# Kernel tuning notes

Measured on AMD Instinct MI355X. Metric: run time of the kernel, lower is better.

The kernel has to match this reference:

```python
"""Hybrid diffusion / flow-matching backbone: 4 interleaved layers over latent tokens plus an un-noised context prefix.

Inputs:
  x      (BATCH, SEQ, D_MODEL)     noisy latent tokens on a grid of width GRID_W (row = t // GRID_W, col = t % GRID_W)
  c      (BATCH, D_MODEL)          per-sample conditioning vector (timestep embedding + pooled condition)
  ctx    (BATCH, CTX_LEN, D_MODEL) context tokens (no grid, no position)
  c_ctx  (D_MODEL,)                learned conditioning vector for context tokens
  plus all per-layer weights.
Output:
  (BATCH, SEQ, D_MODEL) latent stream after the final RMSNorm.

Layer i uses token mixer (i mod 3): 0 = short gated convolution, 1 = grouped-query attention with
qk-RMSNorm and 2-D axial rotary, 2 = multi-head latent attention with a decoupled 2-D rotary key.
Every layer is followed by a SwiGLU FFN. All sub-layers: pre-RMSNorm + adaLN shift/scale/gate.
Context and latent tokens share every layer weight; context reads only context, latents read
context + latents (one softmax over [context keys ; latent keys]).
"""
import jax, jax.numpy as jnp
from jax import lax

D_MODEL = 1024
BATCH = 8
SEQ = 2048
DEPTH = 4

GRID_W = 64
CTX_LEN = 256
N_MIXERS = 3
Q_BLOCK = 128
ROPE_THETA = 10000.0
EPS = 1e-6
N_MOD = 6
FFN_HIDDEN = -(-(8 * D_MODEL) // (3 * 256)) * 256
CONV_WIDTH = 3
GQA_HEAD_DIM = 128
GQA_HEADS = D_MODEL // GQA_HEAD_DIM
GQA_KV_HEADS = max(GQA_HEADS // 4, 1)
GQA_GROUP = GQA_HEADS // GQA_KV_HEADS
GQA_SCALE = GQA_HEAD_DIM ** -0.5
MLA_HEADS = D_MODEL // 128
MLA_NOPE = 128
MLA_ROPE = 64
MLA_V = 128
MLA_KV_RANK = D_MODEL // 4
MLA_Q_RANK = 3 * MLA_KV_RANK
MLA_SCALE = (MLA_NOPE + MLA_ROPE) ** -0.5
N_A = (DEPTH + 2) // 3
N_B = (DEPTH + 1) // 3
N_C = DEPTH // 3


def rmsnorm(x, g):
    x32 = x.astype(jnp.float32)
    y = x32 * lax.rsqrt(jnp.mean(x32 * x32, axis=-1, keepdims=True) + EPS)
    return (y * g.astype(jnp.float32)).astype(x.dtype)


def modulation(cond_act, w, b):
    m = cond_act @ w + b
    return jnp.split(m[:, None, :], N_MOD, axis=-1)


def modulate(x, g, shift, scale):
    return rmsnorm(x, g) * (1 + scale) + shift


def swiglu(h, w1, w3, w2):
    return (jax.nn.silu(h @ w1) * (h @ w3)) @ w2


def axial_angles(rows, cols, rot_dim):
    n = rot_dim // 4
    freqs = ROPE_THETA ** (-jnp.arange(n, dtype=jnp.float32) / n)
    return jnp.concatenate([rows[:, None] * freqs, cols[:, None] * freqs], axis=-1)


def apply_rope(x, ang):
    half = ang.shape[-1]
    shape = (1, ang.shape[0]) + (1,) * (x.ndim - 3) + (half,)
    cos = jnp.cos(ang).reshape(shape)
    sin = jnp.sin(ang).reshape(shape)
    x32 = x.astype(jnp.float32)
    x1, x2 = x32[..., :half], x32[..., half:]
    return jnp.concatenate([x1 * cos - x2 * sin, x1 * sin + x2 * cos], axis=-1).astype(x.dtype)


def attend(q, k, v, scale):
    s = jnp.einsum('bqkgd,btkd->bkgqt', q, k, preferred_element_type=jnp.float32) * scale
    p = jax.nn.softmax(s, axis=-1).astype(v.dtype)
    return jnp.einsum('bkgqt,btkd->bqkgd', p, v)


def blocked_attend(q, k, v, scale):
    B, S = q.shape[0], q.shape[1]
    nb = S // Q_BLOCK
    qb = jnp.moveaxis(q.reshape((B, nb, Q_BLOCK) + q.shape[2:]), 1, 0)
    out = lax.map(lambda qq: attend(qq, k, v, scale), qb)
    out = jnp.moveaxis(out, 0, 1)
    return out.reshape((B, S) + out.shape[3:])


def short_conv_mixer(h, w_in, conv_w, w_out):
    S = h.shape[1]
    b_gate, c_gate, xv = jnp.split(h @ w_in, 3, axis=-1)
    pad = CONV_WIDTH // 2
    u = jnp.pad(c_gate * xv, ((0, 0), (pad, pad), (0, 0)))
    z = u[:, 0:S] * conv_w[0]
    for k in range(1, CONV_WIDTH):
        z = z + u[:, k:k + S] * conv_w[k]
    return (b_gate * z) @ w_out


def gqa_mixer(h_ctx, h_lat, wq, wk, wv, q_norm_g, k_norm_g, wo, ang, ctx_out):
    def proj(h):
        B, S, _ = h.shape
        q = (h @ wq).reshape(B, S, GQA_KV_HEADS, GQA_GROUP, GQA_HEAD_DIM)
        k = (h @ wk).reshape(B, S, GQA_KV_HEADS, GQA_HEAD_DIM)
        v = (h @ wv).reshape(B, S, GQA_KV_HEADS, GQA_HEAD_DIM)
        return rmsnorm(q, q_norm_g), rmsnorm(k, k_norm_g), v
    q_c, k_c, v_c = proj(h_ctx)
    q_l, k_l, v_l = proj(h_lat)
    q_l = apply_rope(q_l, ang)
    k_l = apply_rope(k_l, ang)
    k_all = jnp.concatenate([k_c, k_l], axis=1)
    v_all = jnp.concatenate([v_c, v_l], axis=1)
    B, S = h_lat.shape[0], h_lat.shape[1]
    y_l = blocked_attend(q_l, k_all, v_all, GQA_SCALE).reshape(B, S, GQA_HEADS * GQA_HEAD_DIM) @ wo
    y_c = None
    if ctx_out:
        L = h_ctx.shape[1]
        y_c = attend(q_c, k_c, v_c, GQA_SCALE).reshape(B, L, GQA_HEADS * GQA_HEAD_DIM) @ wo
    return y_c, y_l


def mla_project(h, w_dq, q_norm_g, w_uq, w_dkv, kv_norm_g, w_ukv, ang):
    B, S, _ = h.shape
    cq = rmsnorm(h @ w_dq, q_norm_g)
    q = (cq @ w_uq).reshape(B, S, MLA_HEADS, MLA_NOPE + MLA_ROPE)
    q_nope, q_pe = q[..., :MLA_NOPE], q[..., MLA_NOPE:]
    ckv_pe = h @ w_dkv
    ckv = rmsnorm(ckv_pe[..., :MLA_KV_RANK], kv_norm_g)
    k_pe = ckv_pe[..., None, MLA_KV_RANK:]
    kv = (ckv @ w_ukv).reshape(B, S, MLA_HEADS, MLA_NOPE + MLA_V)
    k_nope, v = kv[..., :MLA_NOPE], kv[..., MLA_NOPE:]
    if ang is not None:
        q_pe = apply_rope(q_pe, ang)
        k_pe = apply_rope(k_pe, ang)
    q = jnp.concatenate([q_nope, q_pe], axis=-1)[:, :, :, None, :]
    k = jnp.concatenate([k_nope, jnp.broadcast_to(k_pe, (B, S, MLA_HEADS, MLA_ROPE))], axis=-1)
    return q, k, v


def mla_mixer(h_ctx, h_lat, w_dq, q_norm_g, w_uq, w_dkv, kv_norm_g, w_ukv, wo, ang, ctx_out):
    q_c, k_c, v_c = mla_project(h_ctx, w_dq, q_norm_g, w_uq, w_dkv, kv_norm_g, w_ukv, None)
    q_l, k_l, v_l = mla_project(h_lat, w_dq, q_norm_g, w_uq, w_dkv, kv_norm_g, w_ukv, ang)
    k_all = jnp.concatenate([k_c, k_l], axis=1)
    v_all = jnp.concatenate([v_c, v_l], axis=1)
    B, S = h_lat.shape[0], h_lat.shape[1]
    y_l = blocked_attend(q_l, k_all, v_all, MLA_SCALE).reshape(B, S, MLA_HEADS * MLA_V) @ wo
    y_c = None
    if ctx_out:
        L = h_ctx.shape[1]
        y_c = attend(q_c, k_c, v_c, MLA_SCALE).reshape(B, L, MLA_HEADS * MLA_V) @ wo
    return y_c, y_l


def setup_inputs(seed: int = 0) -> dict:
    key = jax.random.key(seed)
    ks = iter(jax.random.split(key, 40))
    D = D_MODEL
    f32 = jnp.float32

    def w(shape, fan_in, mult=1.0):
        return jax.random.normal(next(ks), shape, f32) * (mult * fan_in ** -0.5)

    def gain(shape):
        return 1.0 + 0.02 * jax.random.normal(next(ks), shape, f32)

    return {
        'x': jax.random.normal(next(ks), (BATCH, SEQ, D), f32),
        'c': jax.random.normal(next(ks), (BATCH, D), f32),
        'ctx': jax.random.normal(next(ks), (BATCH, CTX_LEN, D), f32),
        'c_ctx': jax.random.normal(next(ks), (D,), f32),
        'ada_w': w((DEPTH, D, N_MOD * D), D, 0.5),
        'ada_b': 0.02 * jax.random.normal(next(ks), (DEPTH, N_MOD * D), f32),
        'norm1_g': gain((DEPTH, D)),
        'norm2_g': gain((DEPTH, D)),
        'ffn_w1': w((DEPTH, D, FFN_HIDDEN), D),
        'ffn_w3': w((DEPTH, D, FFN_HIDDEN), D),
        'ffn_w2': w((DEPTH, FFN_HIDDEN, D), FFN_HIDDEN),
        'conv_w_in': w((N_A, D, 3 * D), D),
        'conv_w': w((N_A, CONV_WIDTH, D), CONV_WIDTH),
        'conv_w_out': w((N_A, D, D), D),
        'gqa_wq': w((N_B, D, GQA_HEADS * GQA_HEAD_DIM), D),
        'gqa_wk': w((N_B, D, GQA_KV_HEADS * GQA_HEAD_DIM), D),
        'gqa_wv': w((N_B, D, GQA_KV_HEADS * GQA_HEAD_DIM), D),
        'gqa_q_norm': gain((N_B, GQA_HEAD_DIM)),
        'gqa_k_norm': gain((N_B, GQA_HEAD_DIM)),
        'gqa_wo': w((N_B, GQA_HEADS * GQA_HEAD_DIM, D), GQA_HEADS * GQA_HEAD_DIM),
        'mla_w_dq': w((N_C, D, MLA_Q_RANK), D),
        'mla_q_norm': gain((N_C, MLA_Q_RANK)),
        'mla_w_uq': w((N_C, MLA_Q_RANK, MLA_HEADS * (MLA_NOPE + MLA_ROPE)), MLA_Q_RANK),
        'mla_w_dkv': w((N_C, D, MLA_KV_RANK + MLA_ROPE), D),
        'mla_kv_norm': gain((N_C, MLA_KV_RANK)),
        'mla_w_ukv': w((N_C, MLA_KV_RANK, MLA_HEADS * (MLA_NOPE + MLA_V)), MLA_KV_RANK),
        'mla_wo': w((N_C, MLA_HEADS * MLA_V, D), MLA_HEADS * MLA_V),
        'final_g': gain((D,)),
    }


def reference(x, c, ctx, c_ctx, ada_w, ada_b, norm1_g, norm2_g, ffn_w1, ffn_w3, ffn_w2,
              conv_w_in, conv_w, conv_w_out,
              gqa_wq, gqa_wk, gqa_wv, gqa_q_norm, gqa_k_norm, gqa_wo,
              mla_w_dq, mla_q_norm, mla_w_uq, mla_w_dkv, mla_kv_norm, mla_w_ukv, mla_wo,
              final_g):
    S = x.shape[1]
    ROWS = S // GRID_W
    rows = jnp.repeat(jnp.arange(ROWS, dtype=jnp.float32), GRID_W)
    cols = jnp.tile(jnp.arange(GRID_W, dtype=jnp.float32), ROWS)
    ang_gqa = axial_angles(rows, cols, GQA_HEAD_DIM)
    ang_mla = axial_angles(rows, cols, MLA_ROPE)

    cond_lat = jax.nn.silu(c)
    cond_ctx = jax.nn.silu(c_ctx)[None]

    for i in range(DEPTH):
        kind = i % N_MIXERS
        j = i // N_MIXERS
        ctx_out = i < DEPTH - 1
        sh1, sc1, g1, sh2, sc2, g2 = modulation(cond_lat, ada_w[i], ada_b[i])
        csh1, csc1, cg1, csh2, csc2, cg2 = modulation(cond_ctx, ada_w[i], ada_b[i])

        h_lat = modulate(x, norm1_g[i], sh1, sc1)
        h_ctx = modulate(ctx, norm1_g[i], csh1, csc1) if (ctx_out or kind != 0) else None

        if kind == 0:
            y_lat = short_conv_mixer(h_lat, conv_w_in[j], conv_w[j], conv_w_out[j])
            y_ctx = short_conv_mixer(h_ctx, conv_w_in[j], conv_w[j], conv_w_out[j]) if ctx_out else None
        elif kind == 1:
            y_ctx, y_lat = gqa_mixer(h_ctx, h_lat, gqa_wq[j], gqa_wk[j], gqa_wv[j],
                                     gqa_q_norm[j], gqa_k_norm[j], gqa_wo[j], ang_gqa, ctx_out)
        else:
            y_ctx, y_lat = mla_mixer(h_ctx, h_lat, mla_w_dq[j], mla_q_norm[j], mla_w_uq[j],
                                     mla_w_dkv[j], mla_kv_norm[j], mla_w_ukv[j], mla_wo[j],
                                     ang_mla, ctx_out)

        x = x + g1 * y_lat
        x = x + g2 * swiglu(modulate(x, norm2_g[i], sh2, sc2), ffn_w1[i], ffn_w3[i], ffn_w2[i])
        if ctx_out:
            ctx = ctx + cg1 * y_ctx
            ctx = ctx + cg2 * swiglu(modulate(ctx, norm2_g[i], csh2, csc2), ffn_w1[i], ffn_w3[i], ffn_w2[i])

    return rmsnorm(x, final_g)
```

## Files before the change

kernel.hip:

```cpp
#include <hip/hip_runtime.h>
#include <hip/hip_cooperative_groups.h>
#include <cstdio>
#include <cstdint>
namespace cg = cooperative_groups;

#define LAS __attribute__((address_space(3)))
typedef unsigned short bf16_t;
typedef short bf16x8 __attribute__((ext_vector_type(8)));
typedef short s16x4 __attribute__((ext_vector_type(4)));
typedef float f32x4 __attribute__((ext_vector_type(4)));
typedef float f32x16 __attribute__((ext_vector_type(16)));
typedef unsigned u32x4 __attribute__((ext_vector_type(4)));
typedef unsigned u32x2 __attribute__((ext_vector_type(2)));
#define DI __device__ __forceinline__

constexpr int NB = 8, SEQ = 2048, DM = 1024, CTXL = 256, RPB = SEQ + CTXL  , T = NB * RPB  ;
constexpr int FF = 2816, NMOD = 6 * DM;
constexpr float EPS = 1e-6f;
constexpr int NTHREADS = 512, NWAVES = 8;

constexpr size_t AL(size_t x) { return (x + 255) / 256 * 256; }
constexpr size_t WS_XC = 0;
constexpr size_t WS_MOD = WS_XC + AL((size_t)NB * CTXL * DM * 4);
constexpr size_t WS_RGC = WS_MOD + AL((size_t)4 * 9 * NMOD * 4);
constexpr size_t WS_RGS = WS_RGC + AL((size_t)SEQ * 64 * 4);
constexpr size_t WS_RMC = WS_RGS + AL((size_t)SEQ * 64 * 4);
constexpr size_t WS_RMS = WS_RMC + AL((size_t)SEQ * 32 * 4);
constexpr size_t WS_H = WS_RMS + AL((size_t)SEQ * 32 * 4);
constexpr size_t WS_BUF1 = WS_H + AL((size_t)T * DM * 2);
constexpr size_t WS_ACT = WS_BUF1 + AL((size_t)T * 2048 * 2);
constexpr size_t WS_CQ = WS_ACT + AL((size_t)T * FF * 2);
constexpr size_t WS_CKV = WS_CQ + AL((size_t)T * 768 * 2);
constexpr size_t WS_KPE = WS_CKV + AL((size_t)T * 256 * 2);
constexpr size_t WS_WUP = WS_KPE + AL((size_t)T * 64 * 2);
constexpr size_t SZ_WUP = (size_t)2 * FF * DM * 2;
constexpr size_t WS_WDN = WS_WUP + 4 * SZ_WUP;
constexpr size_t SZ_WDN = (size_t)DM * FF * 2;
constexpr size_t WS_WCI = WS_WDN + 4 * SZ_WDN;
constexpr size_t SZ_WCI = (size_t)3072 * DM * 2;
constexpr size_t WS_WCO = WS_WCI + 2 * SZ_WCI;
constexpr size_t SZ_WSQ = (size_t)DM * DM * 2;
constexpr size_t WS_WQKV = WS_WCO + 2 * SZ_WSQ;
constexpr size_t WS_WGO = WS_WQKV + (size_t)1536 * DM * 2;
constexpr size_t WS_WD = WS_WGO + SZ_WSQ;
constexpr size_t WS_WUQ = WS_WD + (size_t)1280 * DM * 2;
constexpr size_t WS_WUKV = WS_WUQ + (size_t)1536 * 768 * 2;
constexpr size_t WS_WMO = WS_WUKV + (size_t)2048 * 256 * 2;
constexpr size_t WS_SS = WS_WMO + SZ_WSQ;
constexpr size_t WS_SHWI = WS_SS + AL((size_t)10 * T * 4);
constexpr size_t WS_SHWU = WS_SHWI + AL((size_t)4 * 9 * 3072 * 4);
constexpr size_t WS_CTL = WS_SHWU + AL((size_t)4 * 9 * 5632 * 4);
constexpr size_t CTL_BYTES = 16384;
constexpr size_t WS_END = WS_CTL + CTL_BYTES;
static_assert((size_t)T * (1536 + 768 + 256) * 2 <= (size_t)T * FF * 2, "QM | CQ | CKV fit in the FFN hidden buffer");
constexpr size_t WS_XS = WS_CQ;
static_assert(WS_CKV == WS_CQ + (size_t)T * 768 * 2 && WS_KPE == WS_CKV + (size_t)T * 256 * 2, "CQ|CKV contiguous = XS");
static_assert(WS_END <= (size_t)400 * 1000 * 1000, "workspace budget");

constexpr int LDS_BYTES = 131072 + 4096 + 4096;

struct Params { const float* in[28]; float* out; unsigned char* ws; };

DI unsigned f2bf(float f) { unsigned u = __float_as_uint(f); return (u + 0x7fffu + ((u >> 16) & 1u)) >> 16; }
DI unsigned pk2(float lo, float hi) { return f2bf(lo) | (f2bf(hi) << 16); }
DI float bf2f(unsigned short b) { return __uint_as_float(((unsigned)b) << 16); }
DI float bflo(unsigned w) { return __uint_as_float(w << 16); }
DI float bfhi(unsigned w) { return __uint_as_float(w & 0xffff0000u); }
DI unsigned cvt_pk_bf16(float lo, float hi) { unsigned r; asm volatile("v_cvt_pk_bf16_f32 %0, %1, %2" : "=v"(r) : "v"(lo), "v"(hi)); return r; }
DI float wave_sum(float v) {
#pragma unroll
    for (int o = 1; o < 64; o <<= 1) v += __shfl_xor(v, o);
    return v;
}
DI int otid() { int t = threadIdx.x; asm volatile("" : "+v"(t)); return t; }
#define LDS_WAIT() asm volatile("s_waitcnt lgkmcnt(0)" ::: "memory")

namespace pg8 {
constexpr int BM = 256, BK = 64, HALF = 128, HTB = HALF * BK * 2, STAGE_BYTES = 8 * HTB, NXCD = 8, WGM = 8;
DI int lds_byte(int r, int c) { const int st = (r >> 4) * 2 + (c >> 5), rr = r & 15, cc = c & 31, ob = rr * 64 + cc * 2; return st * 1024 + (ob ^ (((ob >> 9) & 1) << 5)); }
DI void stage_rc(int b, int& R, int& C) { const int st = b / 1024, sb = b % 1024, swz = sb ^ (((sb >> 9) & 1) << 5); R = (st >> 1) * 16 + swz / 64; C = (st & 1) * 32 + (swz % 64) / 2; }
DI int perm32(int rho) { const int n = rho >> 4, i = rho & 15; return 8 * (i >> 2) + 4 * n + (i & 3); }

struct Unit { int pm, pn, k0, nt, part; };
struct Gemm { const bf16_t* A; const bf16_t* Bt; int lda, K; };

struct Sched {
    int nM, nN, nwg, G, c, latonly, ntk, skew, split;
    DI void init(int latonly_, int N, int G_, int c_, int K_ = DM, int skew_ = 0, int split_ = 0) { latonly = latonly_; nM = latonly_ ? 64 : 72; nN = N / BM; nwg = nM * nN; G = G_; c = c_; ntk = K_ / BK; skew = skew_; split = split_; }
    DI bool next(int i, Unit& u) const {
        long L = (long)i * G + c;
        if (split) {
            if (L >= 256 + 128) return false;
            if (L < 256) { int wgid = (int)L; { const int q = 256 / NXCD, xcd = wgid % NXCD, off = wgid / NXCD; wgid = xcd * q + off; }
                const int nig = WGM * 4, gid = wgid / nig, fm = gid * WGM; const int pm = fm + ((wgid % nig) % WGM); u.pn = (wgid % nig) / WGM;
                u.pm = (pm >> 3) * 9 + 1 + (pm & 7); u.k0 = 0; u.nt = ntk; u.part = 0; }
            else { const int idx = (int)L - 256, tile = idx >> 2, seg = idx & 3; u.pm = (tile >> 2) * 9; u.pn = tile & 3; u.part = 1 + seg;
                if (ntk == 44) { u.k0 = (seg >> 1) * 22 + (seg & 1) * 12; u.nt = (seg & 1) ? 10 : 12; } else { u.k0 = seg * 4; u.nt = 4; } }
            return true;
        }
        if (skew && G == 256) {
            if (c < 128) { if (i > 0) return false; L = c; } else L = c + 128 * i; }
        if (L >= nwg) return false;
        u.k0 = 0; u.nt = ntk; u.part = 0;
        int wgid = (int)L; { const int q = nwg / NXCD, r = nwg % NXCD, xcd = wgid % NXCD, off = wgid / NXCD; wgid = (xcd < r ? xcd * (q + 1) : r * (q + 1) + (xcd - r) * q) + off; }
        const int nig = WGM * nN, gid = wgid / nig, fm = gid * WGM, gsz = (nM - fm) < WGM ? (nM - fm) : WGM;
        int pm = fm + ((wgid % nig) % gsz); u.pn = (wgid % nig) / gsz;
        u.pm = latonly ? (pm >> 3) * 9 + 1 + (pm & 7) : pm; return true;
    }
    DI void a_ready(const Unit&) const {}
    DI void done(const Unit&) const {}
};

template <class Epi, class SchedT>
DI void gemm_phase(LAS unsigned char* lds, const Gemm g, const SchedT& S, const Epi& E) {
    const int tid = otid(), wid = __builtin_amdgcn_readfirstlane(tid >> 6), lane = tid & 63, wr = wid >> 2, wc = wid & 3, fr = lane & 15, fq = lane >> 4;
    const int K = g.K, lda = g.lda;
    unsigned voffA[2], voffB[2];
#pragma unroll
    for (int i = 0; i < 2; ++i) { int R, C; stage_rc(tid * 16 + i * 8192, R, C); const int Rb = Epi::PERM ? ((R & ~31) + perm32(R & 31)) : R;
        voffA[i] = (unsigned)(R * lda + C) * 2u; voffB[i] = (unsigned)(Rb * K + C) * 2u; }
    const size_t kstep = (size_t)(BK * 2);
    const size_t hstepA = (size_t)HALF * lda * 2, hstepB = (size_t)HALF * K * 2;
    const size_t tstepA = 2 * hstepA, tstepB = 2 * hstepB;
    const unsigned ldsw = (unsigned)wid * 1024u;
    const int aoff = lds_byte(wr * 64 + fr, fq * 8), boff = lds_byte(wc * 32 + fr, fq * 8);
#define PG8_SA(b, h) (((b) * 2 + (h)) * HTB)
#define PG8_SB(b, h) ((4 + (b) * 2 + (h)) * HTB)
#define PG8_STAGE(bufoff, gbase, voff) do { _Pragma("unroll") for (int _i = 0; _i < 2; ++_i) \
        __builtin_amdgcn_global_load_lds((const unsigned*)((const char*)(gbase) + (voff)[_i]), (LAS unsigned*)(lds + (bufoff) + ldsw + _i * 8192), 16, 0, 0); } while (0)
#define PG8_LDA(dst, b, h) do { _Pragma("unroll") for (int m = 0; m < 4; ++m) _Pragma("unroll") for (int k = 0; k < 2; ++k) dst[m][k] = *(const LAS bf16x8*)(lds + PG8_SA(b, h) + aoff + m * 2048 + k * 1024); } while (0)
#define PG8_LDB(dst, b, h) do { _Pragma("unroll") for (int n = 0; n < 2; ++n) _Pragma("unroll") for (int k = 0; k < 2; ++k) dst[n][k] = *(const LAS bf16x8*)(lds + PG8_SB(b, h) + boff + n * 2048 + k * 1024); } while (0)
#define PG8_MMA(ai, bj, At, Bt) do { __builtin_amdgcn_s_setprio(1); _Pragma("unroll") for (int m = 0; m < 4; ++m) _Pragma("unroll") for (int n = 0; n < 2; ++n) _Pragma("unroll") for (int k = 0; k < 2; ++k) \
        acc[ai][bj][m][n] = __builtin_amdgcn_mfma_f32_16x16x32_bf16(Bt[n][k], At[m][k], acc[ai][bj][m][n], 0, 0, 0); __builtin_amdgcn_s_setprio(0); } while (0)
#define PG8_WAIT_V(n) asm volatile("s_waitcnt vmcnt(" #n ")" ::: "memory")
#define PG8_WAIT_L(n) asm volatile("s_waitcnt lgkmcnt(" #n ")" ::: "memory")
#define PG8_BAR __builtin_amdgcn_s_barrier()
#define PG8_SCHED __builtin_amdgcn_sched_barrier(0)
    Unit cur, nxt; int ui = 0;
    if (!S.next(0, cur)) return;
    f32x4 acc[2][2][4][2];
#pragma unroll
    for (int a = 0; a < 2; ++a)
#pragma unroll
        for (int b = 0; b < 2; ++b)
#pragma unroll
            for (int m = 0; m < 4; ++m)
#pragma unroll
                for (int n = 0; n < 2; ++n) acc[a][b][m][n] = (f32x4){0.f, 0.f, 0.f, 0.f};
    bf16x8 At[4][2], B0[2][2], B1[2][2];
    const char* cA = (const char*)g.A + (size_t)cur.pm * tstepA + (size_t)cur.k0 * kstep; const char* cB = (const char*)g.Bt + (size_t)cur.pn * tstepB + (size_t)cur.k0 * kstep;
    S.a_ready(cur);
    PG8_STAGE(PG8_SB(0, 0), cB, voffB); PG8_STAGE(PG8_SB(0, 1), cB + hstepB, voffB); PG8_STAGE(PG8_SA(0, 0), cA, voffA); PG8_STAGE(PG8_SA(0, 1), cA + hstepA, voffA);
    if (wr == 1) PG8_BAR;
    PG8_WAIT_V(2); PG8_BAR;
    PG8_STAGE(PG8_SB(1, 0), cB + kstep, voffB); PG8_STAGE(PG8_SA(1, 0), cA + kstep, voffA); PG8_STAGE(PG8_SB(1, 1), cB + hstepB + kstep, voffB);
    PG8_WAIT_V(6); PG8_BAR;
    for (;;) {
        const bool has_next = S.next(ui + 1, nxt);
        const char* nA = has_next ? (const char*)g.A + (size_t)nxt.pm * tstepA + (size_t)nxt.k0 * kstep : cA; const char* nB = has_next ? (const char*)g.Bt + (size_t)nxt.pn * tstepB + (size_t)nxt.k0 * kstep : cB;
        const int nt = cur.nt;
        for (int t = 0; t < nt; t += 2) {
            const bool last = (t == nt - 2);
            const char* a1 = cA + (size_t)(t + 1) * kstep;
            const char* a2 = last ? nA : cA + (size_t)(t + 2) * kstep; const char* b2 = last ? nB : cB + (size_t)(t + 2) * kstep;
            const char* a3 = a2 + kstep; const char* b3 = b2 + kstep;
            if (last && has_next) S.a_ready(nxt);
            PG8_LDB(B0, 0, 0); PG8_LDB(B1, 0, 1); PG8_SCHED; PG8_LDA(At, 0, 0); PG8_STAGE(PG8_SA(1, 1), a1 + hstepA, voffA);
            PG8_WAIT_V(8); PG8_WAIT_L(0); PG8_BAR; PG8_MMA(0, 0, At, B0); PG8_MMA(0, 1, At, B1); PG8_BAR; PG8_SCHED;
            PG8_LDA(At, 0, 1); PG8_STAGE(PG8_SB(0, 0), b2, voffB); PG8_STAGE(PG8_SB(0, 1), b2 + hstepB, voffB); PG8_STAGE(PG8_SA(0, 0), a2, voffA);
            PG8_WAIT_V(8); PG8_WAIT_L(0); PG8_BAR; PG8_MMA(1, 0, At, B0); PG8_MMA(1, 1, At, B1); PG8_BAR; PG8_SCHED;
            PG8_LDB(B0, 1, 0); PG8_LDB(B1, 1, 1); PG8_SCHED; PG8_LDA(At, 1, 0); PG8_STAGE(PG8_SA(0, 1), a2 + hstepA, voffA);
            PG8_WAIT_V(8); PG8_WAIT_L(0); PG8_BAR; PG8_MMA(0, 0, At, B0); PG8_MMA(0, 1, At, B1); PG8_BAR; PG8_SCHED;
            PG8_LDA(At, 1, 1); PG8_STAGE(PG8_SB(1, 0), b3, voffB); PG8_STAGE(PG8_SB(1, 1), b3 + hstepB, voffB); PG8_STAGE(PG8_SA(1, 0), a3, voffA);
            PG8_WAIT_V(8); PG8_WAIT_L(0); PG8_BAR; PG8_MMA(1, 0, At, B0); PG8_MMA(1, 1, At, B1); PG8_BAR; PG8_SCHED;
        }
        if (wr == 0) PG8_BAR;
        E(acc, cur, wr, wc, fr, fq); S.done(cur);
        if (!has_next) break;
#pragma unroll
        for (int a = 0; a < 2; ++a)
#pragma unroll
            for (int b = 0; b < 2; ++b)
#pragma unroll
                for (int m = 0; m < 4; ++m)
#pragma unroll
                    for (int n = 0; n < 2; ++n) acc[a][b][m][n] = (f32x4){0.f, 0.f, 0.f, 0.f};
        cur = nxt; cA = nA; cB = nB; ++ui;
        if (wr == 1) PG8_BAR;
    }
    PG8_WAIT_V(0);
    PG8_BAR;
#undef PG8_SA
#undef PG8_SB
#undef PG8_STAGE
#undef PG8_LDA
#undef PG8_LDB
#undef PG8_MMA
#undef PG8_WAIT_V
#undef PG8_WAIT_L
#undef PG8_BAR
#undef PG8_SCHED
}

enum { EK_CONVIN = 0, EK_RESID = 1, EK_BF16 = 2, EK_SWIGLU = 3, EK_F32 = 4, EK_MLAQ = 5, EK_MLAD = 6, EK_QKV = 7 };
typedef f32x4 AccT[2][2][4][2];

template <int KIND> struct Epi {
    static constexpr bool PERM = (KIND != EK_RESID && KIND != EK_F32);
    bf16_t* O; int ldc;
    float* Cf;
    const float* srcL; const float* srcC; float* dstL; float* dstC; const float* gate;
    const float* cosT; const float* sinT;
    float inv_n;
    LAS unsigned char* xlds;
    float* slab;
    bf16_t* O2; bf16_t* O3; const float* g1; const float* g2; float* ssa; float* ssb;
    const float* ss; const float* shw; int shwN;
    const float* gnext; const float* scnext; float* ssnext; bf16_t* XS;

    DI void coefs(int mi, int row0, int colbase, int nstep, float (&rs)[2][4], f32x4 (&sw)[2][2]) const {
        const float in_ = inv_n > 0.f ? inv_n : (1.f / DM);
#pragma unroll
        for (int ai = 0; ai < 2; ++ai)
#pragma unroll
            for (int m = 0; m < 4; ++m) rs[ai][m] = ss ? 1.0f / sqrtf(ss[row0 + ai * HALF + m * 16] * in_ + EPS) : 1.f;
#pragma unroll
        for (int bj = 0; bj < 2; ++bj)
#pragma unroll
            for (int n = 0; n < 2; ++n) sw[bj][n] = shw ? *(const f32x4*)(shw + (size_t)mi * shwN + colbase + bj * HALF + n * nstep) : (f32x4){0.f, 0.f, 0.f, 0.f};
    }

    DI void operator()(const AccT& acc, const Unit& u, int wr, int wc, int fr, int fq) const {
        const int row0 = u.pm * BM + wr * 64 + fr;
        const int mi_ = (u.pm % 9 == 0) ? 8 : u.pm / 9;
        if constexpr (KIND == EK_RESID) {
            const int b = u.pm / 9, tq = u.pm - b * 9, mi = tq == 0 ? 8 : b;
            const size_t rowbase = tq == 0 ? (size_t)b * CTXL : (size_t)b * SEQ + (size_t)(tq - 1) * 256;
            const float* src = tq == 0 ? srcC : srcL; float* dst = tq == 0 ? dstC : dstL;
            const int col0 = u.pn * BM + wc * 32 + 4 * fq;
            if (u.part) {
                float* sp = slab + (size_t)((b * 4 + u.pn) * 4 + (u.part - 1)) * 65536 + (size_t)(wr * 64 + fr) * 256 + wc * 32 + 4 * fq;
#pragma unroll
                for (int ai = 0; ai < 2; ++ai)
#pragma unroll
                    for (int m = 0; m < 4; ++m)
#pragma unroll
                        for (int bj = 0; bj < 2; ++bj)
#pragma unroll
                            for (int n = 0; n < 2; ++n) *(f32x4*)(sp + (ai * HALF + m * 16) * 256 + bj * HALF + n * 16) = acc[ai][bj][m][n];
                return;
            }
            f32x4 gv[2][2], gsv[2][2]; const bool fuse = gnext != nullptr;
#pragma unroll
            for (int bj = 0; bj < 2; ++bj)
#pragma unroll
                for (int n = 0; n < 2; ++n) { gv[bj][n] = *(const f32x4*)(gate + (size_t)mi * NMOD + col0 + bj * HALF + n * 16);
                    if (fuse) { const f32x4 g4 = *(const f32x4*)(gnext + col0 + bj * HALF + n * 16), s4 = *(const f32x4*)(scnext + (size_t)mi * NMOD + col0 + bj * HALF + n * 16); gsv[bj][n] = g4 * (s4 + 1.0f); }
                    else gsv[bj][n] = (f32x4){0.f, 0.f, 0.f, 0.f}; }
            float sq[2][4];
#pragma unroll
            for (int ai = 0; ai < 2; ++ai)
#pragma unroll
                for (int mh = 0; mh < 2; ++mh) {
                    f32x4 xv[2][2][2];
#pragma unroll
                    for (int mm = 0; mm < 2; ++mm)
#pragma unroll
                        for (int bj = 0; bj < 2; ++bj)
#pragma unroll
                            for (int n = 0; n < 2; ++n) xv[mm][bj][n] = *(const f32x4*)(src + (rowbase + wr * 64 + fr + ai * HALF + (2 * mh + mm) * 16) * DM + col0 + bj * HALF + n * 16);
#pragma unroll
                    for (int mm = 0; mm < 2; ++mm) { const int m = 2 * mh + mm; const size_t off = (rowbase + wr * 64 + fr + ai * HALF + m * 16) * DM + col0; float sacc = 0.f;
                        bf16_t* xsp = XS + (size_t)(row0 + ai * HALF + m * 16) * DM + col0;
#pragma unroll
                        for (int bj = 0; bj < 2; ++bj)
#pragma unroll
                            for (int n = 0; n < 2; ++n) { const size_t o = off + bj * HALF + n * 16;
                                const f32x4 xn = xv[mm][bj][n] + gv[bj][n] * acc[ai][bj][m][n];
                                *(f32x4*)(dst + o) = xn;
                                if (fuse) { sacc += (xn.x * xn.x + xn.y * xn.y) + (xn.z * xn.z + xn.w * xn.w); const f32x4 xs = xn * gsv[bj][n];
                                    u32x2 w2; w2.x = cvt_pk_bf16(xs.x, xs.y); w2.y = cvt_pk_bf16(xs.z, xs.w); *(u32x2*)(xsp + bj * HALF + n * 16) = w2; } }
                        sq[ai][m] = sacc; }
                }
            if (fuse) {
#pragma unroll
                for (int ai = 0; ai < 2; ++ai)
#pragma unroll
                    for (int m = 0; m < 4; ++m) { float t = sq[ai][m]; t += __shfl_xor(t, 16); t += __shfl_xor(t, 32);
                        if (fq == 0) atomicAdd(ssnext + row0 + ai * HALF + m * 16, t); }
            }
        } else if constexpr (KIND == EK_F32) {
            const int col0 = u.pn * BM + wc * 32 + 4 * fq;
            float rs[2][4]; f32x4 sw[2][2]; coefs(mi_, row0, col0, 16, rs, sw);
#pragma unroll
            for (int ai = 0; ai < 2; ++ai)
#pragma unroll
                for (int m = 0; m < 4; ++m) { float* rowp = Cf + (size_t)(row0 + ai * HALF + m * 16) * ldc + col0;
#pragma unroll
                    for (int bj = 0; bj < 2; ++bj)
#pragma unroll
                        for (int n = 0; n < 2; ++n) *(f32x4*)(rowp + bj * HALF + n * 16) = acc[ai][bj][m][n] * rs[ai][m] + sw[bj][n]; }
        } else if constexpr (KIND == EK_BF16) {
            const int col0 = u.pn * BM + wc * 32 + 8 * fq;
            float rs[2][4]; f32x4 sw[2][2]; coefs(mi_, row0, col0, 4, rs, sw);
#pragma unroll
            for (int ai = 0; ai < 2; ++ai)
#pragma unroll
                for (int m = 0; m < 4; ++m) { bf16_t* rowp = O + (size_t)(row0 + ai * HALF + m * 16) * ldc + col0;
#pragma unroll
                    for (int bj = 0; bj < 2; ++bj) { const f32x4 v0 = acc[ai][bj][m][0] * rs[ai][m] + sw[bj][0], v1 = acc[ai][bj][m][1] * rs[ai][m] + sw[bj][1];
                        u32x4 w; w.x = cvt_pk_bf16(v0[0], v0[1]); w.y = cvt_pk_bf16(v0[2], v0[3]); w.z = cvt_pk_bf16(v1[0], v1[1]); w.w = cvt_pk_bf16(v1[2], v1[3]);
                        *(u32x4*)(rowp + bj * HALF) = w; } }
        } else if constexpr (KIND == EK_CONVIN) {
            float rs[2][4]; f32x4 sw[2][2]; coefs(mi_, row0, u.pn * BM + wc * 32 + 8 * fq, 4, rs, sw);
            if (u.pn < 4) {
                const int col0 = u.pn * BM + wc * 32 + 8 * fq;
#pragma unroll
                for (int ai = 0; ai < 2; ++ai)
#pragma unroll
                    for (int m = 0; m < 4; ++m) { bf16_t* rowp = O + (size_t)(row0 + ai * HALF + m * 16) * 2048 + col0;
#pragma unroll
                        for (int bj = 0; bj < 2; ++bj) { const f32x4 v0 = acc[ai][bj][m][0] * rs[ai][m] + sw[bj][0], v1 = acc[ai][bj][m][1] * rs[ai][m] + sw[bj][1];
                            u32x4 w; w.x = cvt_pk_bf16(v0[0], v0[1]); w.y = cvt_pk_bf16(v0[2], v0[3]); w.z = cvt_pk_bf16(v1[0], v1[1]); w.w = cvt_pk_bf16(v1[2], v1[3]);
                            *(u32x4*)(rowp + bj * HALF) = w; } }
            } else {
                const int col0 = 1024 + (u.pn - 4) * HALF + wc * 32 + 8 * fq;
#pragma unroll
                for (int ai = 0; ai < 2; ++ai)
#pragma unroll
                    for (int m = 0; m < 4; ++m) { bf16_t* rowp = O + (size_t)(row0 + ai * HALF + m * 16) * 2048 + col0;
                        const f32x4 v0 = (acc[ai][0][m][0] * rs[ai][m] + sw[0][0]) * (acc[ai][1][m][0] * rs[ai][m] + sw[1][0]);
                        const f32x4 v1 = (acc[ai][0][m][1] * rs[ai][m] + sw[0][1]) * (acc[ai][1][m][1] * rs[ai][m] + sw[1][1]);
                        u32x4 w; w.x = cvt_pk_bf16(v0[0], v0[1]); w.y = cvt_pk_bf16(v0[2], v0[3]); w.z = cvt_pk_bf16(v1[0], v1[1]); w.w = cvt_pk_bf16(v1[2], v1[3]);
                        *(u32x4*)rowp = w; }
            }
        } else if constexpr (KIND == EK_SWIGLU) {
            const int col0 = u.pn * HALF + wc * 32 + 8 * fq;
            float rs[2][4]; f32x4 sw[2][2]; coefs(mi_, row0, u.pn * BM + wc * 32 + 8 * fq, 4, rs, sw);
#pragma unroll
            for (int ai = 0; ai < 2; ++ai)
#pragma unroll
                for (int m = 0; m < 4; ++m) { bf16_t* rowp = O + (size_t)(row0 + ai * HALF + m * 16) * FF + col0;
                    f32x4 v[2];
#pragma unroll
                    for (int n = 0; n < 2; ++n) { const f32x4 a = acc[ai][0][m][n] * rs[ai][m] + sw[0][n], bb = acc[ai][1][m][n] * rs[ai][m] + sw[1][n];
                        const f32x4 t = a * (-1.4426950408889634f); f32x4 e;
                        e.x = __builtin_amdgcn_exp2f(t.x); e.y = __builtin_amdgcn_exp2f(t.y); e.z = __builtin_amdgcn_exp2f(t.z); e.w = __builtin_amdgcn_exp2f(t.w);
                        const f32x4 d = e + 1.0f; f32x4 r;
                        r.x = __builtin_amdgcn_rcpf(d.x); r.y = __builtin_amdgcn_rcpf(d.y); r.z = __builtin_amdgcn_rcpf(d.z); r.w = __builtin_amdgcn_rcpf(d.w);
                        v[n] = (a * bb) * r; }
                    u32x4 w; w.x = cvt_pk_bf16(v[0][0], v[0][1]); w.y = cvt_pk_bf16(v[0][2], v[0][3]); w.z = cvt_pk_bf16(v[1][0], v[1][1]); w.w = cvt_pk_bf16(v[1][2], v[1][3]);
                    *(u32x4*)rowp = w; }
        } else if constexpr (KIND == EK_QKV) {
            float rs[2][4]; f32x4 sw[2][2]; coefs(mi_, row0, u.pn * BM + wc * 32 + 8 * fq, 4, rs, sw);
            LAS float* xch = (LAS float*)xlds;
            const int wid8 = wr * 4 + wc;
            f32x4 v[2][4][2][2];
#pragma unroll
            for (int ai = 0; ai < 2; ++ai)
#pragma unroll
                for (int m = 0; m < 4; ++m) { float sacc = 0.f;
#pragma unroll
                    for (int bj = 0; bj < 2; ++bj)
#pragma unroll
                        for (int n = 0; n < 2; ++n) { const f32x4 t = acc[ai][bj][m][n] * rs[ai][m] + sw[bj][n]; v[ai][m][bj][n] = t; sacc += (t.x * t.x + t.y * t.y) + (t.z * t.z + t.w * t.w); }
                    sacc += __shfl_xor(sacc, 16); sacc += __shfl_xor(sacc, 32);
                    if (fq == 0) xch[wid8 * 128 + (ai * 4 + m) * 16 + fr] = sacc; }
            asm volatile("s_waitcnt lgkmcnt(0)" ::: "memory"); __builtin_amdgcn_s_barrier(); asm volatile("" ::: "memory");
            if (u.pn < 5) {
                const int hd = 2 * u.pn + (wc >> 1), dd = 32 * (wc & 1) + 8 * fq;
                const float* gg = (u.pn < 4 ? g1 : g2);
                f32x4 ga[2][2];
#pragma unroll
                for (int bj = 0; bj < 2; ++bj)
#pragma unroll
                    for (int n = 0; n < 2; ++n) ga[bj][n] = *(const f32x4*)(gg + bj * 64 + dd + 4 * n);
                const int tq = u.pm % 9; const bool lat = tq != 0;
#pragma unroll
                for (int ai = 0; ai < 2; ++ai)
#pragma unroll
                    for (int m = 0; m < 4; ++m) { const int slot = (ai * 4 + m) * 16 + fr, lrow = wr * 64 + fr + ai * HALF + m * 16;
                        const float tot = xch[wid8 * 128 + slot] + xch[(wid8 ^ 1) * 128 + slot];
                        const float rn = 1.0f / sqrtf(tot * (1.f / 128.f) + EPS);
                        bf16_t* rowp = O + (size_t)(u.pm * BM + lrow) * 1536 + hd * 128 + dd;
                        f32x4 o1[2], o2[2];
#pragma unroll
                        for (int n = 0; n < 2; ++n) { const f32x4 y1 = v[ai][m][0][n] * rn * ga[0][n], y2 = v[ai][m][1][n] * rn * ga[1][n];
                            if (lat) { const int pos = (tq - 1) * 256 + lrow; const f32x4 cv = *(const f32x4*)(cosT + pos * 64 + dd + 4 * n), sv = *(const f32x4*)(sinT + pos * 64 + dd + 4 * n);
                                o1[n] = y1 * cv - y2 * sv; o2[n] = y1 * sv + y2 * cv; }
                            else { o1[n] = y1; o2[n] = y2; } }
                        u32x4 w; w.x = cvt_pk_bf16(o1[0][0], o1[0][1]); w.y = cvt_pk_bf16(o1[0][2], o1[0][3]); w.z = cvt_pk_bf16(o1[1][0], o1[1][1]); w.w = cvt_pk_bf16(o1[1][2], o1[1][3]);
                        *(u32x4*)rowp = w;
                        w.x = cvt_pk_bf16(o2[0][0], o2[0][1]); w.y = cvt_pk_bf16(o2[0][2], o2[0][3]); w.z = cvt_pk_bf16(o2[1][0], o2[1][1]); w.w = cvt_pk_bf16(o2[1][2], o2[1][3]);
                        *(u32x4*)(rowp + 64) = w; }
            } else {
                const int col0 = u.pn * BM + wc * 32 + 8 * fq;
#pragma unroll
                for (int ai = 0; ai < 2; ++ai)
#pragma unroll
                    for (int m = 0; m < 4; ++m) { bf16_t* rowp = O + (size_t)(row0 + ai * HALF + m * 16) * 1536 + col0;
#pragma unroll
                        for (int bj = 0; bj < 2; ++bj) { const f32x4 v0 = v[ai][m][bj][0], v1 = v[ai][m][bj][1];
                            u32x4 w; w.x = cvt_pk_bf16(v0[0], v0[1]); w.y = cvt_pk_bf16(v0[2], v0[3]); w.z = cvt_pk_bf16(v1[0], v1[1]); w.w = cvt_pk_bf16(v1[2], v1[3]);
                            *(u32x4*)(rowp + bj * HALF) = w; } }
            }
            asm volatile("s_waitcnt lgkmcnt(0)" ::: "memory"); __builtin_amdgcn_s_barrier(); asm volatile("" ::: "memory");
        } else if constexpr (KIND == EK_MLAD) {
            float rs[2][4]; f32x4 sw[2][2]; coefs(mi_, row0, u.pn * BM + wc * 32 + 8 * fq, 4, rs, sw);
            if (u.pn < 4) {
                const bool isq = u.pn < 3;
                bf16_t* base = isq ? O : O2; const int ld = isq ? 768 : 256; const int cbase = (isq ? u.pn * BM : 0) + wc * 32 + 8 * fq;
                const float* gg = (isq ? g1 : g2) + cbase; float* ssp = isq ? ssa : ssb;
                f32x4 gvv[2][2];
#pragma unroll
                for (int bj = 0; bj < 2; ++bj)
#pragma unroll
                    for (int n = 0; n < 2; ++n) gvv[bj][n] = *(const f32x4*)(gg + bj * HALF + 4 * n);
#pragma unroll
                for (int ai = 0; ai < 2; ++ai)
#pragma unroll
                    for (int m = 0; m < 4; ++m) { const int row = row0 + ai * HALF + m * 16; float sacc = 0.f;
#pragma unroll
                        for (int bj = 0; bj < 2; ++bj) { const f32x4 v0 = acc[ai][bj][m][0] * rs[ai][m] + sw[bj][0], v1 = acc[ai][bj][m][1] * rs[ai][m] + sw[bj][1];
                            sacc += ((v0.x * v0.x + v0.y * v0.y) + (v0.z * v0.z + v0.w * v0.w)) + ((v1.x * v1.x + v1.y * v1.y) + (v1.z * v1.z + v1.w * v1.w));
                            const f32x4 o0 = v0 * gvv[bj][0], o1 = v1 * gvv[bj][1];
                            u32x4 w; w.x = cvt_pk_bf16(o0[0], o0[1]); w.y = cvt_pk_bf16(o0[2], o0[3]); w.z = cvt_pk_bf16(o1[0], o1[1]); w.w = cvt_pk_bf16(o1[2], o1[3]);
                            *(u32x4*)(base + (size_t)row * ld + cbase + bj * HALF) = w; }
                        sacc += __shfl_xor(sacc, 16); sacc += __shfl_xor(sacc, 32);
                        if (fq == 0) atomicAdd(ssp + row, sacc); }
            } else if (wc == 0) {
                const int tq = u.pm % 9; const bool lat = tq != 0;
#pragma unroll
                for (int ai = 0; ai < 2; ++ai)
#pragma unroll
                    for (int m = 0; m < 4; ++m) { const int lrow = wr * 64 + fr + ai * HALF + m * 16;
                        bf16_t* rowp = O3 + (size_t)(u.pm * BM + lrow) * 64 + 8 * fq;
                        f32x4 o1[2], o2[2];
#pragma unroll
                        for (int n = 0; n < 2; ++n) { const f32x4 x1 = acc[ai][0][m][n] * rs[ai][m] + sw[0][n], x2 = acc[ai][1][m][n] * rs[ai][m] + sw[1][n];
                            if (lat) { const int pos = (tq - 1) * 256 + lrow; const f32x4 cv = *(const f32x4*)(cosT + pos * 32 + 8 * fq + 4 * n), sv = *(const f32x4*)(sinT + pos * 32 + 8 * fq + 4 * n);
                                o1[n] = x1 * cv - x2 * sv; o2[n] = x1 * sv + x2 * cv; }
                            else { o1[n] = x1; o2[n] = x2; } }
                        u32x4 w; w.x = cvt_pk_bf16(o1[0][0], o1[0][1]); w.y = cvt_pk_bf16(o1[0][2], o1[0][3]); w.z = cvt_pk_bf16(o1[1][0], o1[1][1]); w.w = cvt_pk_bf16(o1[1][2], o1[1][3]);
                        *(u32x4*)rowp = w;
                        w.x = cvt_pk_bf16(o2[0][0], o2[0][1]); w.y = cvt_pk_bf16(o2[0][2], o2[0][3]); w.z = cvt_pk_bf16(o2[1][0], o2[1][1]); w.w = cvt_pk_bf16(o2[1][2], o2[1][3]);
                        *(u32x4*)(rowp + 32) = w; }
            }
        } else {
            float rs[2][4]; f32x4 sw[2][2]; coefs(mi_, row0, 0, 4, rs, sw);
            if (u.pn < 4) {
#pragma unroll
                for (int ai = 0; ai < 2; ++ai)
#pragma unroll
                    for (int m = 0; m < 4; ++m) { bf16_t* rowp = O + (size_t)(row0 + ai * HALF + m * 16) * 1536 + wc * 32 + 8 * fq;
#pragma unroll
                        for (int bj = 0; bj < 2; ++bj) { const f32x4 v0 = acc[ai][bj][m][0] * rs[ai][m], v1 = acc[ai][bj][m][1] * rs[ai][m];
                            u32x4 w; w.x = cvt_pk_bf16(v0[0], v0[1]); w.y = cvt_pk_bf16(v0[2], v0[3]); w.z = cvt_pk_bf16(v1[0], v1[1]); w.w = cvt_pk_bf16(v1[2], v1[3]);
                            *(u32x4*)(rowp + (2 * u.pn + bj) * 192) = w; } }
            } else {
                const int head = 4 * (u.pn - 4) + wc, j0 = 8 * fq;
                const int tq = u.pm % 9; const bool lat = tq != 0;
#pragma unroll
                for (int ai = 0; ai < 2; ++ai)
#pragma unroll
                    for (int m = 0; m < 4; ++m) { const int lrow = wr * 64 + fr + ai * HALF + m * 16;
                        bf16_t* rowp = O + (size_t)(u.pm * BM + lrow) * 1536 + head * 192 + 128 + j0;
                        f32x4 o1[2], o2[2];
                        if (lat) { const int pos = (tq - 1) * 256 + lrow;
#pragma unroll
                            for (int n = 0; n < 2; ++n) { const f32x4 cv = *(const f32x4*)(cosT + pos * 32 + j0 + 4 * n), sv = *(const f32x4*)(sinT + pos * 32 + j0 + 4 * n);
                                const f32x4 x1 = acc[ai][0][m][n] * rs[ai][m], x2 = acc[ai][1][m][n] * rs[ai][m]; o1[n] = x1 * cv - x2 * sv; o2[n] = x1 * sv + x2 * cv; }
                        } else { o1[0] = acc[ai][0][m][0] * rs[ai][m]; o1[1] = acc[ai][0][m][1] * rs[ai][m]; o2[0] = acc[ai][1][m][0] * rs[ai][m]; o2[1] = acc[ai][1][m][1] * rs[ai][m]; }
                        u32x4 w; w.x = cvt_pk_bf16(o1[0][0], o1[0][1]); w.y = cvt_pk_bf16(o1[0][2], o1[0][3]); w.z = cvt_pk_bf16(o1[1][0], o1[1][1]); w.w = cvt_pk_bf16(o1[1][2], o1[1][3]);
                        *(u32x4*)rowp = w;
                        w.x = cvt_pk_bf16(o2[0][0], o2[0][1]); w.y = cvt_pk_bf16(o2[0][2], o2[0][3]); w.z = cvt_pk_bf16(o2[1][0], o2[1][1]); w.w = cvt_pk_bf16(o2[1][2], o2[1][3]);
                        *(u32x4*)(rowp + 32) = w; }
            }
        }
    }
};
}

namespace att {
constexpr int NW = 8, QBLK = 32, KVBLK = 64;
constexpr float THR = 8.f;
constexpr int SHM_V = KVBLK * 128 * 2;
#define SBAR() __builtin_amdgcn_sched_barrier(0)
DI int crow(int r, int hi) { return (r & 3) + 8 * (r >> 2) + 4 * hi; }
DI unsigned cvtpk(float lo, float hi) { unsigned r; asm volatile("v_cvt_pk_bf16_f32 %0, %1, %2" : "=v"(r) : "v"(lo), "v"(hi)); return r; }
DI bf16x8 ld8(const bf16_t* p) { return *reinterpret_cast<const bf16x8*>(p); }

template <int DQK> struct Sc { static constexpr float SCALE = DQK == 128 ? 0.088388347648318440f : 0.072168783648703220f; };

template <int DQK>
DI void partialSM(f32x16& p0, f32x16& p1, float& m_reg, float& mn, float& alpha) {
  constexpr float SCALE = Sc<DQK>::SCALE;
  constexpr float C = SCALE * 1.4426950408889634f;
  float pmax = p0[0];
#pragma unroll
  for (int r = 1; r < 16; ++r) pmax = fmaxf(pmax, p0[r]);
#pragma unroll
  for (int r = 0; r < 16; ++r) pmax = fmaxf(pmax, p1[r]);
  { auto rr = __builtin_amdgcn_permlane32_swap(__float_as_uint(pmax), __float_as_uint(pmax), false, false);
    pmax = fmaxf(__uint_as_float(rr[0]), __uint_as_float(rr[1])); }
  if (__builtin_expect(__all(pmax - m_reg <= THR / SCALE), 1)) { mn = m_reg; alpha = 1.f; }
  else { mn = fmaxf(m_reg, pmax); alpha = __builtin_amdgcn_exp2f((m_reg - mn) * C); m_reg = mn; }
  float mnC = -mn * C;
#pragma unroll
  for (int r = 0; r < 16; ++r) p0[r] = fmaf(p0[r], C, mnC);
#pragma unroll
  for (int r = 0; r < 16; ++r) p1[r] = fmaf(p1[r], C, mnC);
#pragma unroll
  for (int r = 0; r < 16; ++r) p0[r] = __builtin_amdgcn_exp2f(p0[r]);
}
DI void finishSM(f32x16& p0, f32x16& p1, float alpha, float& l_reg, bf16x8& pa0, bf16x8& pa1, bf16x8& pa2, bf16x8& pa3) {
#pragma unroll
  for (int r = 0; r < 16; ++r) p1[r] = __builtin_amdgcn_exp2f(p1[r]);
  float ps = 0;
#pragma unroll
  for (int r = 0; r < 16; ++r) ps += p0[r];
#pragma unroll
  for (int r = 0; r < 16; ++r) ps += p1[r];
  { auto rr = __builtin_amdgcn_permlane32_swap(__float_as_uint(ps), __float_as_uint(ps), false, false);
    ps = __uint_as_float(rr[0]) + __uint_as_float(rr[1]); }
  l_reg = l_reg * alpha + ps;
#define PK4(P, BASE, OUT) do { unsigned a0 = cvtpk(P[BASE + 0], P[BASE + 1]), a1 = cvtpk(P[BASE + 2], P[BASE + 3]);   \
    unsigned b0 = cvtpk(P[BASE + 4], P[BASE + 5]), b1 = cvtpk(P[BASE + 6], P[BASE + 7]);                              \
    auto r0 = __builtin_amdgcn_permlane32_swap(a0, b0, false, false); auto r1 = __builtin_amdgcn_permlane32_swap(a1, b1, false, false); \
    u32x4 w = {r0[0], r1[0], r0[1], r1[1]}; OUT = *reinterpret_cast<bf16x8*>(&w); } while (0)
  PK4(p0, 0, pa0); PK4(p0, 8, pa1); PK4(p1, 0, pa2); PK4(p1, 8, pa3);
#undef PK4
}
#define KSWZ2(row, colB, RB) ((row) * (RB) + ((colB) ^ (((row) & 7) << 4)))
template <int DQK>
DI void qkt(f32x16& p0, f32x16& p1, const char* Ks, const bf16x8* qr, const char* qx, int r32, int hi) {
  constexpr int RB = DQK * 2;
  p0 = f32x16{}; p1 = f32x16{};
#pragma unroll
  for (int d0 = 0; d0 < DQK / 16; ++d0) { int cb = (d0 * 16 + hi * 8) * 2;
    bf16x8 b0 = *reinterpret_cast<const bf16x8*>(Ks + KSWZ2(r32, cb, RB));
    bf16x8 b1 = *reinterpret_cast<const bf16x8*>(Ks + KSWZ2(32 + r32, cb, RB));
    bf16x8 qf; if (d0 < 8) qf = qr[d0 < 8 ? d0 : 0]; else qf = *reinterpret_cast<const bf16x8*>(qx + (d0 - 8) * 1024);
    p0 = __builtin_amdgcn_mfma_f32_32x32x16_bf16(b0, qf, p0, 0, 0, 0);
    p1 = __builtin_amdgcn_mfma_f32_32x32x16_bf16(b1, qf, p1, 0, 0, 0); }
}
DI int v_st(int k, int c) { const int kk = (k & ~0xC) | ((k & 4) << 1) | ((k & 8) >> 1); return ((kk >> 3) * 4 + (c >> 5)) * 512 + ((kk & 7) * 32 + (c & 31)) * 2; }
DI int v_rd_base(int lane) { return ((lane & 3) << 3) | (((lane >> 2) & 3) << 6) | (((lane >> 4) & 1) << 5) | (((lane >> 5) & 1) << 8); }
constexpr int v_rd_off(int d0, int ks, int half) { return d0 * 512 + ks * 4096 + half * 2048; }
template <int OFF> DI s16x4 tr_read(int vb) {
  s16x4 r; asm volatile("ds_read_b64_tr_b16 %0, %1 offset:%2" : "=&v"(r) : "v"(vb), "i"(OFF) : "memory"); return r;
}
template <int D0> DI void pv_one(f32x16& od, int vb, bf16x8 pa0, bf16x8 pa1, bf16x8 pa2, bf16x8 pa3) {
  const s16x4 l0 = tr_read<v_rd_off(D0, 0, 0)>(vb), h0 = tr_read<v_rd_off(D0, 0, 1)>(vb), l1 = tr_read<v_rd_off(D0, 1, 0)>(vb), h1 = tr_read<v_rd_off(D0, 1, 1)>(vb);
  const s16x4 l2 = tr_read<v_rd_off(D0, 2, 0)>(vb), h2 = tr_read<v_rd_off(D0, 2, 1)>(vb), l3 = tr_read<v_rd_off(D0, 3, 0)>(vb), h3 = tr_read<v_rd_off(D0, 3, 1)>(vb);
  asm volatile("s_waitcnt lgkmcnt(0)" ::: "memory"); SBAR();
#define PK(L, H) (bf16x8){L[0], L[1], L[2], L[3], H[0], H[1], H[2], H[3]}
  od = __builtin_amdgcn_mfma_f32_32x32x16_bf16(pa0, PK(l0, h0), od, 0, 0, 0);
  od = __builtin_amdgcn_mfma_f32_32x32x16_bf16(pa1, PK(l1, h1), od, 0, 0, 0);
  od = __builtin_amdgcn_mfma_f32_32x32x16_bf16(pa2, PK(l2, h2), od, 0, 0, 0);
  od = __builtin_amdgcn_mfma_f32_32x32x16_bf16(pa3, PK(l3, h3), od, 0, 0, 0);
#undef PK
}
DI void pv_d0(f32x16* o, int vb, bf16x8 pa0, bf16x8 pa1, bf16x8 pa2, bf16x8 pa3) {
  pv_one<0>(o[0], vb, pa0, pa1, pa2, pa3); pv_one<1>(o[1], vb, pa0, pa1, pa2, pa3); pv_one<2>(o[2], vb, pa0, pa1, pa2, pa3); pv_one<3>(o[3], vb, pa0, pa1, pa2, pa3);
}

template <int DQK, int LDQ, int LDK, int SDEPTH>
DI void attn_body(const bf16_t* Qb, const bf16_t* Kh, const bf16_t* Vh, const bf16_t* Ph, bf16_t* Ob, int seq, char* lds) {
  constexpr int ND = DQK / 16, KRB = DQK * 2, SHM_K = KVBLK * KRB, LDO = 1024;
  const int tid = otid(), wid = tid >> 6, lane = tid & 63, r32 = lane & 31, hi = lane >> 5;
  char* V_lds = lds; char* K_lds = lds + 2 * SHM_V;
  float* ws = (float*)(lds + 2 * SHM_V + 2 * SHM_K) + wid * 64; float* li_l = ws; float* al_l = ws + 32;
  float m_reg = -1e30f, l_reg = 0; f32x16 o[4] = {}; bf16x8 qr[8];
  const bf16_t* Qw = Qb + (long)(wid * QBLK + r32) * LDQ + hi * 8;
#pragma unroll
  for (int d0 = 0; d0 < 8; ++d0) qr[d0] = __builtin_nontemporal_load(reinterpret_cast<const bf16x8*>(Qw + d0 * 16));
  char* qx = lds + 2 * SHM_V + 2 * SHM_K + NW * 256 + wid * 4096 + lane * 16;
  if constexpr (DQK == 192) {
#pragma unroll
    for (int d0 = 8; d0 < ND; ++d0) *reinterpret_cast<bf16x8*>(qx + (d0 - 8) * 1024) = ld8(Qw + d0 * 16);
    asm volatile("s_waitcnt lgkmcnt(0)" ::: "memory");
  }
  const int sr = tid >> 4, sc = (tid & 15) * 8, vst0 = v_st(sr, sc), vst1 = v_st(32 + sr, sc);
  const int pr = tid >> 3, pc = (tid & 7) * 8;
  const int vb0 = (int)(uintptr_t)V_lds + v_rd_base(lane);
  struct { bf16x8 vs0, vs1, ks0, ks1, ps; } sr_[SDEPTH];
#define SLOAD(i, k0) do { sr_[i].vs0 = ld8(&Vh[(long)((k0) + sr) * LDK + sc]); sr_[i].vs1 = ld8(&Vh[(long)((k0) + 32 + sr) * LDK + sc]); \
    sr_[i].ks0 = ld8(&Kh[(long)((k0) + sr) * LDK + sc]); sr_[i].ks1 = ld8(&Kh[(long)((k0) + 32 + sr) * LDK + sc]);                       \
    if constexpr (DQK == 192) sr_[i].ps = ld8(&Ph[(long)((k0) + pr) * 64 + pc]); } while (0)
#define SWRITE(b, i) do { *(bf16x8*)(V_lds + (b) * SHM_V + vst0) = sr_[i].vs0;          \
    *(bf16x8*)(V_lds + (b) * SHM_V + vst1) = sr_[i].vs1; int kc = sc * 2;               \
    *(bf16x8*)(K_lds + (b) * SHM_K + KSWZ2(sr, kc, KRB)) = sr_[i].ks0;                  \
    *(bf16x8*)(K_lds + (b) * SHM_K + KSWZ2(32 + sr, kc, KRB)) = sr_[i].ks1;             \
    if constexpr (DQK == 192) *(bf16x8*)(K_lds + (b) * SHM_K + KSWZ2(pr, 256 + pc * 2, KRB)) = sr_[i].ps; } while (0)
#define SWAIT() do { if constexpr (SDEPTH == 2) { if constexpr (DQK == 192) asm volatile("s_waitcnt vmcnt(5)" ::: "memory"); else asm volatile("s_waitcnt vmcnt(4)" ::: "memory"); } \
    else asm volatile("s_waitcnt vmcnt(0)" ::: "memory"); } while (0)
#define RESC(a) do { if (__any((a) < 1.f)) { if (hi == 0) al_l[r32] = (a); asm volatile("s_waitcnt lgkmcnt(0)" ::: "memory"); \
    _Pragma("unroll") for (int d = 0; d < 4; ++d) _Pragma("unroll") for (int r = 0; r < 16; ++r) o[d][r] *= al_l[crow(r, hi)]; } } while (0)
  f32x16 pA0, pA1, pB0, pB1; float mnA, mnB, alA, alB; bf16x8 pa0, pa1, pa2, pa3; const int NT = seq / KVBLK;
  constexpr int SE = 0, SO = SDEPTH - 1;
  SLOAD(SE, 0); asm volatile("s_waitcnt vmcnt(0)" ::: "memory"); SWRITE(0, SE); __syncthreads();
  qkt<DQK>(pA0, pA1, K_lds, qr, qx, r32, hi); partialSM<DQK>(pA0, pA1, m_reg, mnA, alA);
  SLOAD(SO, KVBLK); if constexpr (SDEPTH == 2) { if (2 < NT) SLOAD(SE, 2 * KVBLK); }
  SWAIT(); SWRITE(1, SO); __syncthreads();
  for (int j = 1; j + 1 < NT; j += 2) {
    SBAR(); qkt<DQK>(pB0, pB1, K_lds + SHM_K, qr, qx, r32, hi);
    finishSM(pA0, pA1, alA, l_reg, pa0, pa1, pa2, pa3); SBAR();
    SLOAD(SO, (j + SDEPTH) * KVBLK); SBAR();
    pv_d0(o, vb0, pa0, pa1, pa2, pa3); partialSM<DQK>(pB0, pB1, m_reg, mnB, alB);
    __syncthreads(); SWAIT(); SWRITE(0, SE);
    RESC(alB); __syncthreads();
    SBAR(); qkt<DQK>(pA0, pA1, K_lds, qr, qx, r32, hi);
    finishSM(pB0, pB1, alB, l_reg, pa0, pa1, pa2, pa3); SBAR();
    if (SDEPTH == 1 || j + 3 < NT) SLOAD(SE, (j + 1 + SDEPTH) * KVBLK); SBAR();
    pv_d0(o, vb0 + (int)SHM_V, pa0, pa1, pa2, pa3); partialSM<DQK>(pA0, pA1, m_reg, mnA, alA);
    __syncthreads(); SWAIT(); SWRITE(1, SO);
    RESC(alA); __syncthreads();
  }
  SBAR(); qkt<DQK>(pB0, pB1, K_lds + SHM_K, qr, qx, r32, hi);
  finishSM(pA0, pA1, alA, l_reg, pa0, pa1, pa2, pa3); SBAR();
  pv_d0(o, vb0, pa0, pa1, pa2, pa3); partialSM<DQK>(pB0, pB1, m_reg, mnB, alB);
  __syncthreads(); RESC(alB);
  finishSM(pB0, pB1, alB, l_reg, pa0, pa1, pa2, pa3); SBAR();
  pv_d0(o, vb0 + (int)SHM_V, pa0, pa1, pa2, pa3);
  if (hi == 0) li_l[r32] = l_reg; asm volatile("s_waitcnt lgkmcnt(0)" ::: "memory");
  float rli[16];
#pragma unroll
  for (int r = 0; r < 16; ++r) rli[r] = __builtin_amdgcn_rcpf(li_l[crow(r, hi)]);
  bf16_t* Ow = Ob + (long)(wid * QBLK) * LDO;
#pragma unroll
  for (int r = 0; r < 16; ++r) { int orow = crow(r, hi);
#pragma unroll
    for (int d0 = 0; d0 < 4; ++d0) Ow[(long)orow * LDO + d0 * 32 + r32] = (bf16_t)f2bf(o[d0][r] * rli[r]); }
#undef SLOAD
#undef SWRITE
#undef SWAIT
#undef RESC
}
}

DI int wrow(int mode, int p0, int n) {
    if (mode == 0) return p0 + n;
    if (mode == 1) { if (n < 1024) return n; const int s = (n - 1024) >> 10, ch = (n - 1024) & 1023; return 1024 + ((ch >> 7) << 8) + (s << 7) + (ch & 127); }
    if (mode == 2) return ((n >> 7) << 8) + (p0 << 7) + (n & 127);
    if (mode == 5) { const int hd = n >> 7, d = n & 127; return p0 + ((hd >> 1) << 8) + ((d >> 6) << 7) + ((hd & 1) << 6) + (d & 63); }
    if (mode == 4) { if (n < 256) return 768 + n; const int j = n - 256; return 1024 + ((j >> 5) << 7) + (j & 31); }
    const int h = n / 192, d = n - h * 192;
    if (d < 128) return ((h >> 1) << 8) + ((h & 1) << 7) + d;
    const int j = d - 128; return 1024 + ((h >> 2) << 8) + ((j >> 5) << 7) + ((h & 3) << 5) + (j & 31);
}
DI void transpose_item(const float* W, int K, int N, bf16_t* WT, int mode, int p0, LAS float* scr, int item, int lane) {
    const int nblk = N / 32, kb = item / nblk, nb = item - kb * nblk, k0 = 64 * kb, n0 = 32 * nb;
#pragma unroll
    for (int i = 0; i < 32; ++i) { const int kk = 2 * i + (lane >> 5); scr[kk * 33 + (lane & 31)] = __builtin_nontemporal_load(W + (size_t)(k0 + kk) * N + n0 + (lane & 31)); }
    LDS_WAIT(); asm volatile("" ::: "memory");
    const int c = lane & 7;
#pragma unroll
    for (int j = 0; j < 4; ++j) { const int n = (lane >> 3) + 8 * j; const LAS float* s = scr + (8 * c) * 33 + n;
        u32x4 o; o.x = pk2(s[0 * 33], s[1 * 33]); o.y = pk2(s[2 * 33], s[3 * 33]); o.z = pk2(s[4 * 33], s[5 * 33]); o.w = pk2(s[6 * 33], s[7 * 33]);
        *(u32x4*)(WT + (size_t)wrow(mode, p0, n0 + n) * K + k0 + 8 * c) = o; }
    LDS_WAIT(); asm volatile("" ::: "memory");
}

DI void transposes_items(const Params& P, LAS unsigned char* lds, int first, int last, int slot, int nslots, int deferred, int lane) {
    unsigned char* ws = P.ws; const int wave = otid() >> 6;
    LAS float* scr = (LAS float*)(lds + 61440 + wave * 8448);
    constexpr int I_FF = 1408, I_L = 3 * I_FF, I_CI = 1536, I_CO = 512, I_CV = I_CI + I_CO;
    constexpr int N0 = 4 * I_L, N1 = N0 + 2 * I_CV, N2 = N1 + 512 + 128 + 128 + 512, N3 = N2 + 384 + 160 + 576 + 256 + 512;
    static_assert(N3 - N0 - I_CV + 3 * I_L == 17888 && I_L + I_CV == 6272, "item counts");
    for (int d = first + slot; d < last; d += nslots) {
        int it;
        if (!deferred) it = d < I_L ? d : N0 + (d - I_L);
        else it = d < 3 * I_L ? I_L + d : N0 + I_CV + (d - 3 * I_L);
        const float* W; int K, N, mode = 0, p0 = 0, item; bf16_t* WT;
        if (it < N0) { const int l = it / I_L, q = it - l * I_L, wh = q / I_FF; item = q - wh * I_FF;
            if (wh == 0) { W = P.in[8] + (size_t)l * DM * FF; K = DM; N = FF; WT = (bf16_t*)(ws + WS_WUP + l * SZ_WUP); mode = 2; p0 = 0; }
            else if (wh == 1) { W = P.in[9] + (size_t)l * DM * FF; K = DM; N = FF; WT = (bf16_t*)(ws + WS_WUP + l * SZ_WUP); mode = 2; p0 = 1; }
            else { W = P.in[10] + (size_t)l * FF * DM; K = FF; N = DM; WT = (bf16_t*)(ws + WS_WDN + l * SZ_WDN); } }
        else if (it < N1) { const int r = it - N0, j = r / I_CV, q = r - j * I_CV;
            if (q < I_CI) { item = q; W = P.in[11] + (size_t)j * DM * 3072; K = DM; N = 3072; WT = (bf16_t*)(ws + WS_WCI + j * SZ_WCI); mode = 1; }
            else { item = q - I_CI; W = P.in[13] + (size_t)j * DM * DM; K = DM; N = DM; WT = (bf16_t*)(ws + WS_WCO + j * SZ_WSQ); } }
        else if (it < N2) { int r = it - N1;
            if (r < 512) { item = r; W = P.in[14]; K = DM; N = DM; WT = (bf16_t*)(ws + WS_WQKV); mode = 5; p0 = 0; }
            else if (r < 640) { item = r - 512; W = P.in[15]; K = DM; N = 256; WT = (bf16_t*)(ws + WS_WQKV); mode = 5; p0 = 1024; }
            else if (r < 768) { item = r - 640; W = P.in[16]; K = DM; N = 256; WT = (bf16_t*)(ws + WS_WQKV); p0 = 1280; }
            else { item = r - 768; W = P.in[19]; K = DM; N = DM; WT = (bf16_t*)(ws + WS_WGO); } }
        else { int r = it - N2;
            if (r < 384) { item = r; W = P.in[20]; K = DM; N = 768; WT = (bf16_t*)(ws + WS_WD); p0 = 0; }
            else if (r < 544) { item = r - 384; W = P.in[23]; K = DM; N = 320; WT = (bf16_t*)(ws + WS_WD); mode = 4; }
            else if (r < 1120) { item = r - 544; W = P.in[22]; K = 768; N = 1536; WT = (bf16_t*)(ws + WS_WUQ); mode = 3; }
            else if (r < 1376) { item = r - 1120; W = P.in[25]; K = 256; N = 2048; WT = (bf16_t*)(ws + WS_WUKV); }
            else { item = r - 1376; W = P.in[26]; K = DM; N = DM; WT = (bf16_t*)(ws + WS_WMO); } }
        transpose_item(W, K, N, WT, mode, p0, scr, item, lane);
    }
}

DI void prologue_phase(const Params& P, LAS unsigned char* lds, int G) {
    const int tid = otid(), lane = tid & 63, wave = tid >> 6;
    unsigned char* ws = P.ws;
    {
        LAS float* sc = (LAS float*)lds; LAS float* red = sc + 9 * DM;
        for (int i = tid; i < 9 * DM; i += NTHREADS) { const int r = i >> 10, k = i & 1023; const float v = r < 8 ? P.in[1][r * DM + k] : P.in[3][k]; sc[i] = v / (1.f + __expf(-v)); }
        __syncthreads();
        float* MOD = (float*)(ws + WS_MOD);
        for (int item = blockIdx.x; item < 4 * 48; item += G) {
            const int l = item / 48, n0 = (item - l * 48) * 128, ks = tid >> 5, cq = tid & 31;
            const float* Wp = P.in[4] + ((size_t)l * DM + ks * 64) * NMOD + n0 + 4 * cq;
            f32x4 a[9];
#pragma unroll
            for (int r = 0; r < 9; ++r) a[r] = (f32x4){0.f, 0.f, 0.f, 0.f};
            const LAS float* s = sc + ks * 64;
#pragma unroll 2
            for (int k4 = 0; k4 < 64; k4 += 4) {
                f32x4 w[4];
#pragma unroll
                for (int q = 0; q < 4; ++q) w[q] = __builtin_nontemporal_load((const f32x4*)(Wp + (size_t)(k4 + q) * NMOD));
#pragma unroll
                for (int r = 0; r < 9; ++r) { const f32x4 sv = *(const LAS f32x4*)(s + r * DM + k4);
                    a[r] += w[0] * sv.x; a[r] += w[1] * sv.y; a[r] += w[2] * sv.z; a[r] += w[3] * sv.w; } }
#pragma unroll
            for (int r = 0; r < 9; ++r) *(LAS f32x4*)(red + (ks * 9 + r) * 128 + 4 * cq) = a[r];
            __syncthreads();
            for (int o = tid; o < 9 * 128; o += NTHREADS) { const int r = o >> 7, c2 = o & 127; float sum = 0.f;
#pragma unroll
                for (int q = 0; q < 16; ++q) sum += red[(q * 9 + r) * 128 + c2];
                MOD[((size_t)l * 9 + r) * NMOD + n0 + c2] = sum + P.in[5][l * NMOD + n0 + c2]; }
            __syncthreads();
        }
    }
    {
        float* gc = (float*)(ws + WS_RGC); float* gs = (float*)(ws + WS_RGS); float* mc = (float*)(ws + WS_RMC); float* ms = (float*)(ws + WS_RMS);
        const int gt = blockIdx.x * NTHREADS + tid, NT_ = G * NTHREADS;
        for (int i = gt; i < SEQ * 96; i += NT_) {
            const int pos = i / 96, a = i - pos * 96; const float row = (float)(pos >> 6), col = (float)(pos & 63);
            if (a < 64) { const int fi = a & 31; const float fr = powf(10000.f, -(float)fi / 32.f); const float ang = (a < 32 ? row : col) * fr;
                gc[pos * 64 + a] = cosf(ang); gs[pos * 64 + a] = sinf(ang); }
            else { const int a2 = a - 64, fi = a2 & 15; const float fr = powf(10000.f, -(float)fi / 16.f); const float ang = (a2 < 16 ? row : col) * fr;
                mc[pos * 32 + a2] = cosf(ang); ms[pos * 32 + a2] = sinf(ang); }
        }
        { u32x4* zs = (u32x4*)(ws + WS_SS); for (int i = gt; i < 10 * T / 4; i += NT_) zs[i] = (u32x4){0u, 0u, 0u, 0u}; }
        { u32x4* z1 = (u32x4*)(ws + WS_WD + (size_t)1056 * DM * 2); u32x4* z2 = (u32x4*)(ws + WS_WD + (size_t)1184 * DM * 2);
          for (int i = gt; i < 96 * DM * 2 / 16; i += NT_) { z1[i] = (u32x4){0u, 0u, 0u, 0u}; z2[i] = (u32x4){0u, 0u, 0u, 0u}; } }
    }
    transposes_items(P, lds, 0, 6272, blockIdx.x * NWAVES + wave, G * NWAVES, 0, lane);
    transposes_items(P, lds, 0, 17888, blockIdx.x * NWAVES + wave, G * NWAVES, 1, lane);
}

DI void prenorm_phase(const float* XL, const float* XC, const float* g, const float* scv, bf16_t* XS, float* SS, int G) {
    const int tid = otid(), lane = tid & 63, gw = blockIdx.x * NWAVES + (tid >> 6), NGW = G * NWAVES;
    for (int r0 = gw; r0 < T; r0 += 3 * NGW) {
        const float* xr[3]; int mi[3], rr[3]; bool ok[3];
#pragma unroll
        for (int q = 0; q < 3; ++q) { const int r = r0 + q * NGW; ok[q] = r < T; rr[q] = ok[q] ? r : r0;
            const int b = rr[q] / RPB, w = rr[q] - b * RPB;
            if (w < CTXL) { xr[q] = XC + (size_t)(b * CTXL + w) * DM; mi[q] = 8; } else { xr[q] = XL + (size_t)(b * SEQ + w - CTXL) * DM; mi[q] = b; } }
        f32x4 v[3][4]; float ss[3];
#pragma unroll
        for (int q = 0; q < 3; ++q)
#pragma unroll
            for (int j = 0; j < 4; ++j) v[q][j] = ((const f32x4*)xr[q])[lane + 64 * j];
#pragma unroll
        for (int q = 0; q < 3; ++q) { float a = 0.f;
#pragma unroll
            for (int j = 0; j < 4; ++j) a += (v[q][j].x * v[q][j].x + v[q][j].y * v[q][j].y) + (v[q][j].z * v[q][j].z + v[q][j].w * v[q][j].w);
            ss[q] = a; }
#pragma unroll
        for (int o = 1; o < 64; o <<= 1)
#pragma unroll
            for (int q = 0; q < 3; ++q) ss[q] += __shfl_xor(ss[q], o);
#pragma unroll
        for (int q = 0; q < 3; ++q) if (ok[q]) {
            if (lane == 0) SS[rr[q]] = ss[q];
#pragma unroll
            for (int j = 0; j < 4; ++j) { const int col = 4 * (lane + 64 * j);
                const f32x4 gv = *(const f32x4*)(g + col), sc = *(const f32x4*)(scv + (size_t)mi[q] * NMOD + col);
                const f32x4 o = v[q][j] * gv * (sc + 1.0f);
                u32x2 w2; w2.x = pk2(o.x, o.y); w2.y = pk2(o.z, o.w);
                *(u32x2*)(XS + (size_t)rr[q] * DM + col) = w2; } }
    }
}
DI void ctxfix_phase(const float* XCsrc, float* XC, const float* slab, const float* gate, const float* g, const float* scv, bf16_t* XS, float* SS, int G) {
    const int tid = otid(), lane = tid & 63, gw = blockIdx.x * NWAVES + (tid >> 6), NGW = G * NWAVES;
    for (int rc = gw; rc < NB * CTXL; rc += NGW) {
        const int b = rc >> 8, w = rc & 255, r = b * RPB + w; float* xr = XC + (size_t)rc * DM; const float* xs_ = XCsrc + (size_t)rc * DM;
        f32x4 v[4]; float ss = 0.f;
#pragma unroll
        for (int j = 0; j < 4; ++j) {
            const float* sp = slab + (size_t)((b * 4 + j) * 4) * 65536 + (size_t)w * 256 + 4 * lane;
            const f32x4 p0 = *(const f32x4*)sp, p1 = *(const f32x4*)(sp + 65536), p2 = *(const f32x4*)(sp + 2 * 65536), p3 = *(const f32x4*)(sp + 3 * 65536);
            const f32x4 x0 = ((const f32x4*)xs_)[lane + 64 * j], gt4 = *(const f32x4*)(gate + (size_t)8 * NMOD + 4 * (lane + 64 * j));
            v[j] = x0 + gt4 * ((p0 + p1) + (p2 + p3));
            ss += (v[j].x * v[j].x + v[j].y * v[j].y) + (v[j].z * v[j].z + v[j].w * v[j].w); }
        ss = wave_sum(ss); if (lane == 0) SS[r] = ss;
#pragma unroll
        for (int j = 0; j < 4; ++j) { const int col = 4 * (lane + 64 * j);
            ((f32x4*)xr)[lane + 64 * j] = v[j];
            const f32x4 gv = *(const f32x4*)(g + col), sc = *(const f32x4*)(scv + (size_t)8 * NMOD + col);
            const f32x4 o = v[j] * gv * (sc + 1.0f);
            u32x2 w2; w2.x = pk2(o.x, o.y); w2.y = pk2(o.z, o.w);
            *(u32x2*)(XS + (size_t)r * DM + col) = w2; }
    }
}
DI void shw_phase(unsigned char* ws, LAS unsigned char* lds, int first, int stride, int set, int lo, int hi) {
    const int tid = otid(), lane = tid & 63, w = tid >> 6;
    const float* MOD = (const float*)(ws + WS_MOD);
    LAS float* shl = (LAS float*)lds; LAS float* red = shl + 9 * DM;
    int cur = -1;
    for (int it = lo + first; it < hi; it += stride) {
        const bf16_t* Wt; const float* sh; float* out; int N, c, cid;
        if (!set) {
            if (it < 48) { cid = 0; c = it; Wt = (const bf16_t*)(ws + WS_WCI); sh = MOD; out = (float*)(ws + WS_SHWI); N = 3072; }
            else { cid = 4; c = it - 48; Wt = (const bf16_t*)(ws + WS_WUP); sh = MOD + 3 * DM; out = (float*)(ws + WS_SHWU); N = 5632; }
        } else {
            if (it < 24) { cid = 1; c = it; Wt = (const bf16_t*)(ws + WS_WQKV); sh = MOD + (size_t)1 * 9 * NMOD; out = (float*)(ws + WS_SHWI) + 1 * 9 * 3072; N = 1536; }
            else if (it < 44) { cid = 2; c = it - 24; Wt = (const bf16_t*)(ws + WS_WD); sh = MOD + (size_t)2 * 9 * NMOD; out = (float*)(ws + WS_SHWI) + 2 * 9 * 3072; N = 1280; }
            else if (it < 92) { cid = 3; c = it - 44; Wt = (const bf16_t*)(ws + WS_WCI + SZ_WCI); sh = MOD + (size_t)3 * 9 * NMOD; out = (float*)(ws + WS_SHWI) + 3 * 9 * 3072; N = 3072; }
            else { const int q = it - 92, l = 1 + q / 88; cid = 4 + l; c = q - (l - 1) * 88; Wt = (const bf16_t*)(ws + WS_WUP + l * SZ_WUP); sh = MOD + (size_t)l * 9 * NMOD + 3 * DM; out = (float*)(ws + WS_SHWU) + (size_t)l * 9 * 5632; N = 5632; }
        }
        if (cid != cur) { __syncthreads(); for (int i = tid; i < 9 * DM; i += NTHREADS) shl[i] = sh[(size_t)(i >> 10) * NMOD + (i & 1023)]; cur = cid; __syncthreads(); }
        const u32x4* wp = (const u32x4*)(Wt + (size_t)(c * 64 + lane) * DM + 128 * w);
        float a[9];
#pragma unroll
        for (int mi = 0; mi < 9; ++mi) a[mi] = 0.f;
#pragma unroll 4
        for (int ch = 0; ch < 16; ++ch) { const u32x4 wv = wp[ch];
            const float e0 = bflo(wv.x), e1 = bfhi(wv.x), e2 = bflo(wv.y), e3 = bfhi(wv.y), e4 = bflo(wv.z), e5 = bfhi(wv.z), e6 = bflo(wv.w), e7 = bfhi(wv.w);
#pragma unroll
            for (int mi = 0; mi < 9; ++mi) { const LAS f32x4* sp = (const LAS f32x4*)(shl + mi * DM + 128 * w + 8 * ch); const f32x4 s0 = sp[0], s1 = sp[1];
                a[mi] += (s0.x * e0 + s0.y * e1) + (s0.z * e2 + s0.w * e3) + (s1.x * e4 + s1.y * e5) + (s1.z * e6 + s1.w * e7); } }
#pragma unroll
        for (int mi = 0; mi < 9; ++mi) red[(w * 9 + mi) * 64 + lane] = a[mi];
        __syncthreads();
        for (int o = tid; o < 9 * 64; o += NTHREADS) { const int mi = o >> 6, c2 = o & 63; float sum = 0.f;
#pragma unroll
            for (int q = 0; q < 8; ++q) sum += red[(q * 9 + mi) * 64 + c2];
            out[(size_t)mi * N + c * 64 + c2] = sum; }
        __syncthreads();
    }
}

DI void conv_phase(const bf16_t* __restrict__ BUF1, const float* __restrict__ cw, bf16_t* __restrict__ H, bool latonly, int G) {
    const int gt = blockIdx.x * NTHREADS + otid(), NT_ = G * NTHREADS;
    if ((NT_ & 127) == 0) {
        const int c8 = (gt & 127) * 8, rstep = NT_ >> 7;
        float w0[8], w1[8], w2[8];
#pragma unroll
        for (int q = 0; q < 8; ++q) { w0[q] = cw[c8 + q]; w1[q] = cw[DM + c8 + q]; w2[q] = cw[2 * DM + c8 + q]; }
#pragma unroll 3
        for (int r = gt >> 7; r < T; r += rstep) {
            const int b = r / RPB, w = r - b * RPB;
            if (latonly && w < CTXL) continue;
            const bool hp = !(w == 0 || w == CTXL), hn = !(w == CTXL - 1 || w == RPB - 1);
            const bf16_t* up = BUF1 + (size_t)r * 2048 + 1024 + c8;
            const u32x4 zero = {0u, 0u, 0u, 0u};
            const u32x4 uc = *(const u32x4*)up, um = hp ? *(const u32x4*)(up - 2048) : zero, un = hn ? *(const u32x4*)(up + 2048) : zero;
            const u32x4 bb = __builtin_nontemporal_load((const u32x4*)(BUF1 + (size_t)r * 2048 + c8));
            u32x4 o;
#pragma unroll
            for (int q = 0; q < 4; ++q) {
                const float z0 = bflo(um[q]) * w0[2 * q] + bflo(uc[q]) * w1[2 * q] + bflo(un[q]) * w2[2 * q];
                const float z1 = bfhi(um[q]) * w0[2 * q + 1] + bfhi(uc[q]) * w1[2 * q + 1] + bfhi(un[q]) * w2[2 * q + 1];
                o[q] = pk2(bflo(bb[q]) * z0, bfhi(bb[q]) * z1);
            }
            *(u32x4*)(H + (size_t)r * DM + c8) = o;
        }
        return;
    }
    for (int idx = gt; idx < T * 128; idx += NT_) {
        const int r = idx >> 7, c8 = (idx & 127) * 8; const int b = r / RPB, w = r - b * RPB;
        if (latonly && w < CTXL) continue;
        const bool hp = !(w == 0 || w == CTXL), hn = !(w == CTXL - 1 || w == RPB - 1);
        const bf16_t* up = BUF1 + (size_t)r * 2048 + 1024 + c8;
        const u32x4 zero = {0u, 0u, 0u, 0u};
        const u32x4 uc = *(const u32x4*)up, um = hp ? *(const u32x4*)(up - 2048) : zero, un = hn ? *(const u32x4*)(up + 2048) : zero;
        const u32x4 bb = *(const u32x4*)(BUF1 + (size_t)r * 2048 + c8);
        u32x4 o;
#pragma unroll
        for (int q = 0; q < 4; ++q) {
            const int ch = c8 + 2 * q;
            const float z0 = bflo(um[q]) * cw[ch] + bflo(uc[q]) * cw[DM + ch] + bflo(un[q]) * cw[2 * DM + ch];
            const float z1 = bfhi(um[q]) * cw[ch + 1] + bfhi(uc[q]) * cw[DM + ch + 1] + bfhi(un[q]) * cw[2 * DM + ch + 1];
            o[q] = pk2(bflo(bb[q]) * z0, bfhi(bb[q]) * z1);
        }
        *(u32x4*)(H + (size_t)r * DM + c8) = o;
    }
}

DI void gqa_qknorm_phase(bf16_t* QKV, const float* qg, const float* kg, const float* cosT, const float* sinT, int G) {
    const int tid = otid(), lane = tid & 63, gw = blockIdx.x * NWAVES + (tid >> 6), NGW = G * NWAVES;
    for (int r = gw; r < T; r += NGW) {
        const int b = r / RPB, w = r - b * RPB; const bool lat = w >= CTXL; const int pos = w - CTXL;
        const float c = lat ? cosT[pos * 64 + lane] : 1.f, s = lat ? sinT[pos * 64 + lane] : 0.f;
        bf16_t* p = QKV + (size_t)r * 1536;
        float x1[10], x2[10], sq[10];
#pragma unroll
        for (int hh = 0; hh < 10; ++hh) { x1[hh] = bf2f(p[hh * 128 + lane]); x2[hh] = bf2f(p[hh * 128 + 64 + lane]); }
#pragma unroll
        for (int hh = 0; hh < 10; ++hh) sq[hh] = x1[hh] * x1[hh] + x2[hh] * x2[hh];
#pragma unroll
        for (int o = 1; o < 64; o <<= 1)
#pragma unroll
            for (int hh = 0; hh < 10; ++hh) sq[hh] += __shfl_xor(sq[hh], o);
        const float qg1 = qg[lane], qg2 = qg[64 + lane], kg1 = kg[lane], kg2 = kg[64 + lane];
#pragma unroll
        for (int hh = 0; hh < 10; ++hh) {
            const float rstd = 1.0f / sqrtf(sq[hh] * (1.f / 128.f) + EPS);
            const float y1 = x1[hh] * rstd * (hh < 8 ? qg1 : kg1), y2 = x2[hh] * rstd * (hh < 8 ? qg2 : kg2);
            p[hh * 128 + lane] = (bf16_t)f2bf(y1 * c - y2 * s); p[hh * 128 + 64 + lane] = (bf16_t)f2bf(y1 * s + y2 * c);
        }
    }
}

DI void mla_norm_phase(const float* C1, const float* qg, const float* kvg, const float* cosT, const float* sinT, bf16_t* CQ, bf16_t* CKV, bf16_t* KPE, int G) {
    const int tid = otid(), lane = tid & 63, gw = blockIdx.x * NWAVES + (tid >> 6), NGW = G * NWAVES;
    for (int r = gw; r < T; r += NGW) {
        const int b = r / RPB, w = r - b * RPB; const bool lat = w >= CTXL; const int pos = w - CTXL;
        const float* cr = C1 + (size_t)r * 1280;
        f32x4 v[3]; float ss = 0.f;
#pragma unroll
        for (int j = 0; j < 3; ++j) { v[j] = ((const f32x4*)cr)[lane + 64 * j]; ss += (v[j].x * v[j].x + v[j].y * v[j].y) + (v[j].z * v[j].z + v[j].w * v[j].w); }
        const float rq = 1.0f / sqrtf(wave_sum(ss) * (1.f / 768.f) + EPS);
#pragma unroll
        for (int j = 0; j < 3; ++j) { const int col = 4 * (lane + 64 * j); const f32x4 gv = *(const f32x4*)(qg + col); const f32x4 o = v[j] * rq * gv;
            u32x2 w2; w2.x = pk2(o.x, o.y); w2.y = pk2(o.z, o.w); *(u32x2*)(CQ + (size_t)r * 768 + col) = w2; }
        const f32x4 kv = ((const f32x4*)(cr + 768))[lane];
        const float rk = 1.0f / sqrtf(wave_sum((kv.x * kv.x + kv.y * kv.y) + (kv.z * kv.z + kv.w * kv.w)) * (1.f / 256.f) + EPS);
        { const f32x4 gv = *(const f32x4*)(kvg + 4 * lane); const f32x4 o = kv * rk * gv;
          u32x2 w2; w2.x = pk2(o.x, o.y); w2.y = pk2(o.z, o.w); *(u32x2*)(CKV + (size_t)r * 256 + 4 * lane) = w2; }
        if (lane < 32) { const float x1 = cr[1024 + lane], x2 = cr[1056 + lane];
            const float c = lat ? cosT[pos * 32 + lane] : 1.f, s = lat ? sinT[pos * 32 + lane] : 0.f;
            KPE[(size_t)r * 64 + lane] = (bf16_t)f2bf(x1 * c - x2 * s); KPE[(size_t)r * 64 + 32 + lane] = (bf16_t)f2bf(x1 * s + x2 * c); }
    }
}

template <int DQK, int LDQ, int LDK, int SDEPTH>
DI void attn_phase(const bf16_t* Q, int qhs, const bf16_t* Kb, const bf16_t* Vb, int khs, int kdiv, const bf16_t* KPE, bf16_t* O, char* lds, int G, int nunits) {
    for (int u = blockIdx.x; u < nunits; u += G) {
        int b, h, qrow, nk;
        if (u < 512) { h = u & 7; const int qb = (u >> 3) & 7; b = u >> 6; qrow = b * RPB + CTXL + qb * 256; nk = RPB; }
        else { const int uc = u - 512; h = uc & 7; b = uc >> 3; qrow = b * RPB; nk = CTXL; }
        const int kvh = h / kdiv; const size_t krow = (size_t)b * RPB;
        att::attn_body<DQK, LDQ, LDK, SDEPTH>(Q + (size_t)qrow * LDQ + h * qhs, Kb + krow * LDK + kvh * khs, Vb + krow * LDK + kvh * khs, KPE + krow * 64,
                                               O + (size_t)qrow * DM + h * 128, nk, lds);
        __syncthreads();
    }
}

#define XB_TMO      128
#define XB_XCNT(j)  (256  + 64 * (j))
#define XB_XSUB(j)  (1280 + 64 * (j))
#define XB_XGEN(j)  (2304 + 64 * (j))
#define XB_TOP      3328
#define XB_TOPGEN   3392
#define XCD_BAR_WORDS 3456
#define XB_SPIN_CAP (1u << 20)
DI unsigned xb_ld(unsigned* p)              { return __hip_atomic_load(p, __ATOMIC_RELAXED, __HIP_MEMORY_SCOPE_AGENT); }
DI unsigned xb_add(unsigned* p, unsigned v) { return __hip_atomic_fetch_add(p, v, __ATOMIC_RELAXED, __HIP_MEMORY_SCOPE_AGENT); }
DI unsigned xb_xcc_id() { return (unsigned)__builtin_amdgcn_s_getreg((3 << 11) | 20) & 0xFu; }
#define XB_SPIN(cond, bar) do { unsigned _sp = 0; while (cond) { __builtin_amdgcn_s_sleep(1); \
    if ((++_sp & 255u) == 0u) { if (xb_ld(&(bar)[XB_TMO])) break; if (_sp > XB_SPIN_CAP) { atomicAdd(&(bar)[XB_TMO], 1u); break; } } } } while (0)
struct XcdBarrier { unsigned* bar; unsigned x; volatile LAS unsigned* st; };
DI XcdBarrier xcd_barrier_post(unsigned* bar, volatile LAS unsigned* st) {
    XcdBarrier b; b.bar = bar; b.x = 0u; b.st = st;
    if (threadIdx.x == 0) { const unsigned x = xb_xcc_id(); st[2] = x; (void)xb_add(&bar[XB_XCNT(x)], 1u); }
    return b;
}
DI void xcd_barrier_complete(unsigned* bar, unsigned x, unsigned& nloc, unsigned& nx) {
    const unsigned G = gridDim.x * gridDim.y * gridDim.z;
    unsigned sum, cnt, mine, sp = 0u;
    for (;;) {
        sum = 0u; cnt = 0u; mine = 0u;
#pragma unroll
        for (unsigned j = 0; j < 16; ++j) { const unsigned c = xb_ld(&bar[XB_XCNT(j)]); sum += c; cnt += (c > 0u) ? 1u : 0u; mine = (j == x) ? c : mine; }
        if (sum == G) break;
        __builtin_amdgcn_s_sleep(1);
        if ((++sp & 255u) == 0u) { if (xb_ld(&bar[XB_TMO])) break; if (sp > XB_SPIN_CAP) { atomicAdd(&bar[XB_TMO], 1u); break; } }
    }
    nloc = mine > 0u ? mine : 1u; nx = cnt > 0u ? cnt : 1u;
}
DI void xcd_barrier(const XcdBarrier& b) {
    asm volatile("s_waitcnt vmcnt(0)" ::: "memory");
    __syncthreads();
    if (threadIdx.x == 0) {
        unsigned* bar = b.bar; asm volatile("" : "+s"(bar));
        __builtin_amdgcn_s_waitcnt(0);
        unsigned nloc = b.st[0], nx = b.st[1]; const unsigned bx = b.st[2];
        if (nloc == 0u) { xcd_barrier_complete(bar, bx, nloc, nx); b.st[0] = nloc; b.st[1] = nx; }
        const unsigned old = xb_add(&bar[XB_XSUB(bx)], 1u);
        const unsigned gen = old / nloc;
        if (old + 1u == (gen + 1u) * nloc) {
            __builtin_amdgcn_fence(__ATOMIC_RELEASE, "agent");
            asm volatile("s_waitcnt vmcnt(0)" ::: "memory");
            const unsigned og = xb_add(&bar[XB_TOP], 1u);
            const unsigned tg = og / nx;
            if (og + 1u == (tg + 1u) * nx) xb_add(&bar[XB_TOPGEN], 1u);
            else XB_SPIN(xb_ld(&bar[XB_TOPGEN]) == tg, bar);
            __builtin_amdgcn_fence(__ATOMIC_ACQUIRE, "agent");
            xb_add(&bar[XB_XGEN(bx)], 1u);
            asm volatile("s_waitcnt vmcnt(0)" ::: "memory");
        } else {
            XB_SPIN(xb_ld(&bar[XB_XGEN(bx)]) == gen, bar);
            __builtin_amdgcn_fence(__ATOMIC_ACQUIRE, "agent");
            asm volatile("s_waitcnt vmcnt(0)" ::: "memory");
        }
    }
    __syncthreads();
}

__global__ void __launch_bounds__(NTHREADS, 2) fwd_megakernel(Params P) {
    extern __shared__ __attribute__((aligned(16))) unsigned char lds_raw[];
    cg::grid_group grid = cg::this_grid();
    LAS unsigned char* lds = (LAS unsigned char*)lds_raw;
    const int G = gridDim.x;
    unsigned char* ws = P.ws;
    volatile LAS unsigned* MISC = (volatile LAS unsigned*)(lds + 131072);
    if (threadIdx.x < 16) MISC[threadIdx.x] = 0u;
    __syncthreads();
    const XcdBarrier xbar = xcd_barrier_post((unsigned*)(ws + WS_CTL), MISC + 8);
#define GRID_SYNC() xcd_barrier(xbar)
    float* XL = P.out; float* XC = (float*)(ws + WS_XC);
    const float* MOD = (const float*)(ws + WS_MOD);
    bf16_t* H = (bf16_t*)(ws + WS_H); bf16_t* BUF1 = (bf16_t*)(ws + WS_BUF1); bf16_t* ACT = (bf16_t*)(ws + WS_ACT);

    bf16_t* XS = (bf16_t*)(ws + WS_XS); float* SS = (float*)(ws + WS_SS);
    prologue_phase(P, lds, G);
    if (G > 65535) grid.sync();
    GRID_SYNC();
    prenorm_phase(P.in[0], P.in[2], P.in[6], MOD + 1 * DM, XS, SS, G);
    shw_phase(ws, lds, blockIdx.x, G, 0, 0, 136); shw_phase(ws, lds, blockIdx.x, G, 1, 0, 356);
    GRID_SYNC();

    for (int L = 0; L < 4; ++L) {
        const int kind = L % 3, j = L / 3; const bool latonly = (L == 3);
        const bool latout = (L >= 2);
        const float* srcL = (L == 0) ? P.in[0] : XL; const float* srcC = (L == 0) ? P.in[2] : XC;
        const float* modL = MOD + (size_t)L * 9 * NMOD;
        const float* ssA = SS + (size_t)(2 * L) * T; const float* ssB = SS + (size_t)(2 * L + 1) * T;
        const float* shwI = (const float*)(ws + WS_SHWI) + (size_t)L * 9 * 3072; const float* shwU = (const float*)(ws + WS_SHWU) + (size_t)L * 9 * 5632;
        const bf16_t* Wout;
        if (kind == 0) {
            { pg8::Gemm g{XS, (const bf16_t*)(ws + WS_WCI + j * SZ_WCI), DM, DM}; pg8::Sched S; S.init(latonly, 3072, G, blockIdx.x);
              pg8::Epi<pg8::EK_CONVIN> E{}; E.O = BUF1; E.ldc = 2048; E.ss = ssA; E.shw = shwI; E.shwN = 3072;
              pg8::gemm_phase(lds, g, S, E); }
            GRID_SYNC();
            conv_phase(BUF1, P.in[12] + (size_t)j * 3 * DM, H, latonly, G);
            GRID_SYNC();
            Wout = (const bf16_t*)(ws + WS_WCO + j * SZ_WSQ);
        } else if (kind == 1) {
            { pg8::Gemm g{XS, (const bf16_t*)(ws + WS_WQKV), DM, DM}; pg8::Sched S; S.init(0, 1536, G, blockIdx.x);
              pg8::Epi<pg8::EK_QKV> E{}; E.O = BUF1; E.ldc = 1536; E.ss = ssA; E.shw = shwI; E.shwN = 1536; E.g1 = P.in[17]; E.g2 = P.in[18];
              E.cosT = (const float*)(ws + WS_RGC); E.sinT = (const float*)(ws + WS_RGS); E.xlds = lds + 131072 + 4096;
              pg8::gemm_phase(lds, g, S, E); }
            GRID_SYNC();
            attn_phase<128, 1536, 1536, 2>(BUF1, 128, BUF1 + 1024, BUF1 + 1280, 128, 4, BUF1, H, (char*)lds_raw, G, 576);
            GRID_SYNC();
            Wout = (const bf16_t*)(ws + WS_WGO);
        } else {
            bf16_t* QM = (bf16_t*)(ws + WS_ACT);
            bf16_t* CQ = QM + (size_t)T * 1536; bf16_t* CKV = CQ + (size_t)T * 768; bf16_t* KPE = (bf16_t*)(ws + WS_KPE);
            float* SSQ = SS + (size_t)8 * T; float* SSKV = SS + (size_t)9 * T;
            { pg8::Gemm g{XS, (const bf16_t*)(ws + WS_WD), DM, DM}; pg8::Sched S; S.init(0, 1280, G, blockIdx.x);
              pg8::Epi<pg8::EK_MLAD> E{}; E.O = CQ; E.O2 = CKV; E.O3 = KPE; E.g1 = P.in[21]; E.g2 = P.in[24]; E.ssa = SSQ; E.ssb = SSKV;
              E.cosT = (const float*)(ws + WS_RMC); E.sinT = (const float*)(ws + WS_RMS); E.ss = ssA; E.shw = shwI; E.shwN = 1280;
              pg8::gemm_phase(lds, g, S, E); }
            GRID_SYNC();
            { pg8::Gemm g{CQ, (const bf16_t*)(ws + WS_WUQ), 768, 768}; pg8::Sched S; S.init(1, 1536, G, blockIdx.x, 768);
              pg8::Epi<pg8::EK_MLAQ> E{}; E.O = QM; E.ldc = 1536; E.cosT = (const float*)(ws + WS_RMC); E.sinT = (const float*)(ws + WS_RMS); E.ss = SSQ; E.inv_n = 1.f / 768.f;
              pg8::gemm_phase(lds, g, S, E); }
            { pg8::Gemm g{CKV, (const bf16_t*)(ws + WS_WUKV), 256, 256}; pg8::Sched S; S.init(0, 2048, G, blockIdx.x, 256, 1);
              pg8::Epi<pg8::EK_BF16> E{}; E.O = BUF1; E.ldc = 2048; E.ss = SSKV; E.inv_n = 1.f / 256.f;
              pg8::gemm_phase(lds, g, S, E); }
            GRID_SYNC();
            attn_phase<192, 1536, 2048, 1>(QM, 192, BUF1, BUF1 + 128, 256, 1, KPE, H, (char*)lds_raw, G, 512);
            GRID_SYNC();
            Wout = (const bf16_t*)(ws + WS_WMO);
        }
        const bool splitk = !latout && G == 256;
        { pg8::Gemm g{H, Wout, DM, DM};
          pg8::Epi<pg8::EK_RESID> E{}; E.srcL = srcL; E.srcC = srcC; E.dstL = XL; E.dstC = XC; E.gate = modL + 2 * DM; E.slab = (float*)BUF1;
          E.gnext = P.in[7] + L * DM; E.scnext = modL + 4 * DM; E.ssnext = SS + (size_t)(2 * L + 1) * T; E.XS = XS;
          pg8::Sched S; S.init(latout, DM, G, blockIdx.x, DM, 0, splitk); pg8::gemm_phase(lds, g, S, E); }
        GRID_SYNC();
        if (splitk) {
            ctxfix_phase(srcC, XC, (const float*)BUF1, modL + 2 * DM, P.in[7] + L * DM, modL + 4 * DM, XS, SS + (size_t)(2 * L + 1) * T, G);
            GRID_SYNC();
        }
        { pg8::Gemm g{XS, (const bf16_t*)(ws + WS_WUP + L * SZ_WUP), DM, DM}; pg8::Sched S; S.init(latout, 2 * FF, G, blockIdx.x);
          pg8::Epi<pg8::EK_SWIGLU> E{}; E.O = ACT; E.ldc = FF; E.ss = ssB; E.shw = shwU; E.shwN = 5632;
          pg8::gemm_phase(lds, g, S, E); }
        GRID_SYNC();
        { pg8::Gemm g{ACT, (const bf16_t*)(ws + WS_WDN + L * SZ_WDN), FF, FF};
          pg8::Epi<pg8::EK_RESID> E{}; E.srcL = XL; E.srcC = XC; E.dstL = XL; E.dstC = XC; E.gate = modL + 5 * DM; E.slab = (float*)BUF1;
          if (L < 3) { E.gnext = P.in[6] + (L + 1) * DM; E.scnext = MOD + (size_t)(L + 1) * 9 * NMOD + 1 * DM; E.ssnext = SS + (size_t)(2 * L + 2) * T; E.XS = XS; }
          pg8::Sched S; S.init(latout, DM, G, blockIdx.x, FF, 0, splitk); pg8::gemm_phase(lds, g, S, E); }
        GRID_SYNC();
        if (splitk) {
            ctxfix_phase(XC, XC, (const float*)BUF1, modL + 5 * DM, P.in[6] + (L + 1) * DM, MOD + (size_t)(L + 1) * 9 * NMOD + 1 * DM, XS, SS + (size_t)(2 * L + 2) * T, G);
            GRID_SYNC();
        }
    }
    const int ftid = otid(), lane = ftid & 63, gw = blockIdx.x * NWAVES + (ftid >> 6), NGW = G * NWAVES;
    for (int r = gw; r < NB * SEQ; r += 2 * NGW) {
        const int r2 = r + NGW; const bool has2 = r2 < NB * SEQ;
        float* xr = XL + (size_t)r * DM; float* xr2 = XL + (size_t)(has2 ? r2 : r) * DM; f32x4 v[4], v2[4]; float ss = 0.f, ss2 = 0.f;
#pragma unroll
        for (int q = 0; q < 4; ++q) { v[q] = __builtin_nontemporal_load((const f32x4*)xr + lane + 64 * q); v2[q] = __builtin_nontemporal_load((const f32x4*)xr2 + lane + 64 * q); }
#pragma unroll
        for (int q = 0; q < 4; ++q) { ss += (v[q].x * v[q].x + v[q].y * v[q].y) + (v[q].z * v[q].z + v[q].w * v[q].w); ss2 += (v2[q].x * v2[q].x + v2[q].y * v2[q].y) + (v2[q].z * v2[q].z + v2[q].w * v2[q].w); }
#pragma unroll
        for (int o = 1; o < 64; o <<= 1) { ss += __shfl_xor(ss, o); ss2 += __shfl_xor(ss2, o); }
        const float rstd = 1.0f / sqrtf(ss * (1.f / DM) + EPS), rstd2 = 1.0f / sqrtf(ss2 * (1.f / DM) + EPS);
#pragma unroll
        for (int q = 0; q < 4; ++q) { const f32x4 gv = ((const f32x4*)P.in[27])[lane + 64 * q]; __builtin_nontemporal_store(v[q] * rstd * gv, (f32x4*)xr + lane + 64 * q); if (has2) __builtin_nontemporal_store(v2[q] * rstd2 * gv, (f32x4*)xr2 + lane + 64 * q); }
    }
}

extern "C" void kernel_launch(void* const* d_in, const int* in_sizes, int n_in, void* d_out, int out_size, void* d_ws, size_t ws_size, hipStream_t stream) {
    static int grid = 0;
    if (grid == 0) {
        if (n_in != 28 || in_sizes[0] != NB * SEQ * DM || out_size != NB * SEQ * DM || ws_size < WS_END) {
            fprintf(stderr, "kernel_launch: shape/workspace mismatch: n_in %d in0 %d out %d ws %zu (need %zu)\n", n_in, n_in > 0 ? in_sizes[0] : -1, out_size, ws_size, (size_t)WS_END); grid = -1; return; }
        int dev = 0, cus = 0, per_cu = 0;
        if (hipGetDevice(&dev) != hipSuccess || hipDeviceGetAttribute(&cus, hipDeviceAttributeMultiprocessorCount, dev) != hipSuccess) { grid = -1; return; }
        if (hipFuncSetAttribute((const void*)fwd_megakernel, hipFuncAttributeMaxDynamicSharedMemorySize, LDS_BYTES) != hipSuccess) { fprintf(stderr, "kernel_launch: hipFuncSetAttribute failed\n"); grid = -1; return; }
        if (hipOccupancyMaxActiveBlocksPerMultiprocessor(&per_cu, (const void*)fwd_megakernel, NTHREADS, LDS_BYTES) != hipSuccess || per_cu < 1) { fprintf(stderr, "kernel_launch: occupancy query says %d\n", per_cu); per_cu = 1; }
        (void)hipGetLastError();
        grid = cus;
    }
    if (grid < 0) return;
    Params p{};
    for (int i = 0; i < 28; ++i) p.in[i] = (const float*)d_in[i];
    p.out = (float*)d_out; p.ws = (unsigned char*)d_ws;
    if (hipMemsetAsync((char*)d_ws + WS_CTL, 0, CTL_BYTES, stream) != hipSuccess) { fprintf(stderr, "kernel_launch: memset failed\n"); return; }
    void* args[] = {&p};
    hipError_t e = hipLaunchCooperativeKernel((const void*)fwd_megakernel, dim3(grid), dim3(NTHREADS), args, LDS_BYTES, stream);
    if (e != hipSuccess) fprintf(stderr, "kernel_launch: cooperative launch failed: %s (grid %d)\n", hipGetErrorString(e), grid);
}
```

Before: 2.586 ms.

## Store residual stream in bf16 and accumulate row sum-of-squares in fixed point

The latent and context residual streams change from fp32 to bf16 in workspace. The prenorm, residual-GEMM epilogue, context-fix and final-norm phases now read and write packed bf16, and the final RMSNorm writes fp32 to the output buffer. Per-row sum-of-squares accumulators become 64-bit fixed-point integers updated with integer atomics, which makes the reduction order-independent. Some nontemporal loads become ordinary loads. The aim is to halve residual memory traffic per layer. The cost is bf16 rounding of the residual at every layer and a fixed-point quantisation of the norm statistics.

Result: no change. 2.551 ms, median of 2 (-1.4%).

```diff
diff --git a/kernel.hip b/kernel.hip
--- a/kernel.hip
+++ b/kernel.hip
@@ -12,6 +12,9 @@
 typedef float f32x16 __attribute__((ext_vector_type(16)));
 typedef unsigned u32x4 __attribute__((ext_vector_type(4)));
 typedef unsigned u32x2 __attribute__((ext_vector_type(2)));
+typedef unsigned long long u64;
+#define SSQ_FIX(x) __float2ull_rn((x) * 1048576.f)
+#define SSQ_UNFIX(u) ((float)(u) * (1.f / 1048576.f))
 #define DI __device__ __forceinline__
 
 constexpr int NB = 8, SEQ = 2048, DM = 1024, CTXL = 256, RPB = SEQ + CTXL  , T = NB * RPB  ;
@@ -47,7 +50,7 @@
 constexpr size_t WS_WUKV = WS_WUQ + (size_t)1536 * 768 * 2;
 constexpr size_t WS_WMO = WS_WUKV + (size_t)2048 * 256 * 2;
 constexpr size_t WS_SS = WS_WMO + SZ_WSQ;
-constexpr size_t WS_SHWI = WS_SS + AL((size_t)10 * T * 4);
+constexpr size_t WS_SHWI = WS_SS + AL((size_t)10 * T * 8);
 constexpr size_t WS_SHWU = WS_SHWI + AL((size_t)4 * 9 * 3072 * 4);
 constexpr size_t WS_CTL = WS_SHWU + AL((size_t)4 * 9 * 5632 * 4);
 constexpr size_t CTL_BYTES = 16384;
@@ -209,21 +212,21 @@
     static constexpr bool PERM = (KIND != EK_RESID && KIND != EK_F32);
     bf16_t* O; int ldc;
     float* Cf;
-    const float* srcL; const float* srcC; float* dstL; float* dstC; const float* gate;
+    const bf16_t* srcL; const bf16_t* srcC; bf16_t* dstL; bf16_t* dstC; const float* gate;
     const float* cosT; const float* sinT;
     float inv_n;
     LAS unsigned char* xlds;
     float* slab;
-    bf16_t* O2; bf16_t* O3; const float* g1; const float* g2; float* ssa; float* ssb;
-    const float* ss; const float* shw; int shwN;
-    const float* gnext; const float* scnext; float* ssnext; bf16_t* XS;
+    bf16_t* O2; bf16_t* O3; const float* g1; const float* g2; u64* ssa; u64* ssb;
+    const u64* ss; const float* shw; int shwN;
+    const float* gnext; const float* scnext; u64* ssnext; bf16_t* XS;
 
     DI void coefs(int mi, int row0, int colbase, int nstep, float (&rs)[2][4], f32x4 (&sw)[2][2]) const {
         const float in_ = inv_n > 0.f ? inv_n : (1.f / DM);
 #pragma unroll
         for (int ai = 0; ai < 2; ++ai)
 #pragma unroll
-            for (int m = 0; m < 4; ++m) rs[ai][m] = ss ? 1.0f / sqrtf(ss[row0 + ai * HALF + m * 16] * in_ + EPS) : 1.f;
+            for (int m = 0; m < 4; ++m) rs[ai][m] = ss ? 1.0f / sqrtf(SSQ_UNFIX(ss[row0 + ai * HALF + m * 16]) * in_ + EPS) : 1.f;
 #pragma unroll
         for (int bj = 0; bj < 2; ++bj)
 #pragma unroll
@@ -236,7 +239,7 @@
         if constexpr (KIND == EK_RESID) {
             const int b = u.pm / 9, tq = u.pm - b * 9, mi = tq == 0 ? 8 : b;
             const size_t rowbase = tq == 0 ? (size_t)b * CTXL : (size_t)b * SEQ + (size_t)(tq - 1) * 256;
-            const float* src = tq == 0 ? srcC : srcL; float* dst = tq == 0 ? dstC : dstL;
+            const bf16_t* src = tq == 0 ? srcC : srcL; bf16_t* dst = tq == 0 ? dstC : dstL;
             const int col0 = u.pn * BM + wc * 32 + 4 * fq;
             if (u.part) {
                 float* sp = slab + (size_t)((b * 4 + u.pn) * 4 + (u.part - 1)) * 65536 + (size_t)(wr * 64 + fr) * 256 + wc * 32 + 4 * fq;
@@ -259,25 +262,24 @@
                     else gsv[bj][n] = (f32x4){0.f, 0.f, 0.f, 0.f}; }
             float sq[2][4];
 #pragma unroll
-            for (int ai = 0; ai < 2; ++ai)
-#pragma unroll
-                for (int mh = 0; mh < 2; ++mh) {
-                    f32x4 xv[2][2][2];
-#pragma unroll
-                    for (int mm = 0; mm < 2; ++mm)
+            for (int ai = 0; ai < 2; ++ai) {
+                    u32x2 xv[4][2][2];
+#pragma unroll
+                    for (int mm = 0; mm < 4; ++mm)
 #pragma unroll
                         for (int bj = 0; bj < 2; ++bj)
 #pragma unroll
-                            for (int n = 0; n < 2; ++n) xv[mm][bj][n] = *(const f32x4*)(src + (rowbase + wr * 64 + fr + ai * HALF + (2 * mh + mm) * 16) * DM + col0 + bj * HALF + n * 16);
-#pragma unroll
-                    for (int mm = 0; mm < 2; ++mm) { const int m = 2 * mh + mm; const size_t off = (rowbase + wr * 64 + fr + ai * HALF + m * 16) * DM + col0; float sacc = 0.f;
+                            for (int n = 0; n < 2; ++n) xv[mm][bj][n] = *(const u32x2*)(src + (rowbase + wr * 64 + fr + ai * HALF + mm * 16) * DM + col0 + bj * HALF + n * 16);
+#pragma unroll
+                    for (int m = 0; m < 4; ++m) { const size_t off = (rowbase + wr * 64 + fr + ai * HALF + m * 16) * DM + col0; float sacc = 0.f;
                         bf16_t* xsp = XS + (size_t)(row0 + ai * HALF + m * 16) * DM + col0;
 #pragma unroll
                         for (int bj = 0; bj < 2; ++bj)
 #pragma unroll
-                            for (int n = 0; n < 2; ++n) { const size_t o = off + bj * HALF + n * 16;
-                                const f32x4 xn = xv[mm][bj][n] + gv[bj][n] * acc[ai][bj][m][n];
-                                *(f32x4*)(dst + o) = xn;
+                            for (int n = 0; n < 2; ++n) { const size_t o = off + bj * HALF + n * 16; const u32x2 t = xv[m][bj][n];
+                                const f32x4 x0 = {bflo(t.x), bfhi(t.x), bflo(t.y), bfhi(t.y)};
+                                const f32x4 xn = x0 + gv[bj][n] * acc[ai][bj][m][n];
+                                u32x2 wx; wx.x = cvt_pk_bf16(xn.x, xn.y); wx.y = cvt_pk_bf16(xn.z, xn.w); *(u32x2*)(dst + o) = wx;
                                 if (fuse) { sacc += (xn.x * xn.x + xn.y * xn.y) + (xn.z * xn.z + xn.w * xn.w); const f32x4 xs = xn * gsv[bj][n];
                                     u32x2 w2; w2.x = cvt_pk_bf16(xs.x, xs.y); w2.y = cvt_pk_bf16(xs.z, xs.w); *(u32x2*)(xsp + bj * HALF + n * 16) = w2; } }
                         sq[ai][m] = sacc; }
@@ -287,7 +289,7 @@
                 for (int ai = 0; ai < 2; ++ai)
 #pragma unroll
                     for (int m = 0; m < 4; ++m) { float t = sq[ai][m]; t += __shfl_xor(t, 16); t += __shfl_xor(t, 32);
-                        if (fq == 0) atomicAdd(ssnext + row0 + ai * HALF + m * 16, t); }
+                        if (fq == 0) atomicAdd(ssnext + row0 + ai * HALF + m * 16, SSQ_FIX(t)); }
             }
         } else if constexpr (KIND == EK_F32) {
             const int col0 = u.pn * BM + wc * 32 + 4 * fq;
@@ -410,7 +412,7 @@
             if (u.pn < 4) {
                 const bool isq = u.pn < 3;
                 bf16_t* base = isq ? O : O2; const int ld = isq ? 768 : 256; const int cbase = (isq ? u.pn * BM : 0) + wc * 32 + 8 * fq;
-                const float* gg = (isq ? g1 : g2) + cbase; float* ssp = isq ? ssa : ssb;
+                const float* gg = (isq ? g1 : g2) + cbase; u64* ssp = isq ? ssa : ssb;
                 f32x4 gvv[2][2];
 #pragma unroll
                 for (int bj = 0; bj < 2; ++bj)
@@ -427,7 +429,7 @@
                             u32x4 w; w.x = cvt_pk_bf16(o0[0], o0[1]); w.y = cvt_pk_bf16(o0[2], o0[3]); w.z = cvt_pk_bf16(o1[0], o1[1]); w.w = cvt_pk_bf16(o1[2], o1[3]);
                             *(u32x4*)(base + (size_t)row * ld + cbase + bj * HALF) = w; }
                         sacc += __shfl_xor(sacc, 16); sacc += __shfl_xor(sacc, 32);
-                        if (fq == 0) atomicAdd(ssp + row, sacc); }
+                        if (fq == 0) atomicAdd(ssp + row, SSQ_FIX(sacc)); }
             } else if (wc == 0) {
                 const int tq = u.pm % 9; const bool lat = tq != 0;
 #pragma unroll
@@ -574,7 +576,7 @@
   float m_reg = -1e30f, l_reg = 0; f32x16 o[4] = {}; bf16x8 qr[8];
   const bf16_t* Qw = Qb + (long)(wid * QBLK + r32) * LDQ + hi * 8;
 #pragma unroll
-  for (int d0 = 0; d0 < 8; ++d0) qr[d0] = __builtin_nontemporal_load(reinterpret_cast<const bf16x8*>(Qw + d0 * 16));
+  for (int d0 = 0; d0 < 8; ++d0) qr[d0] = ld8(Qw + d0 * 16);
   char* qx = lds + 2 * SHM_V + 2 * SHM_K + NW * 256 + wid * 4096 + lane * 16;
   if constexpr (DQK == 192) {
 #pragma unroll
@@ -738,7 +740,7 @@
             else { const int a2 = a - 64, fi = a2 & 15; const float fr = powf(10000.f, -(float)fi / 16.f); const float ang = (a2 < 16 ? row : col) * fr;
                 mc[pos * 32 + a2] = cosf(ang); ms[pos * 32 + a2] = sinf(ang); }
         }
-        { u32x4* zs = (u32x4*)(ws + WS_SS); for (int i = gt; i < 10 * T / 4; i += NT_) zs[i] = (u32x4){0u, 0u, 0u, 0u}; }
+        { u32x4* zs = (u32x4*)(ws + WS_SS); for (int i = gt; i < 10 * T / 2; i += NT_) zs[i] = (u32x4){0u, 0u, 0u, 0u}; }
         { u32x4* z1 = (u32x4*)(ws + WS_WD + (size_t)1056 * DM * 2); u32x4* z2 = (u32x4*)(ws + WS_WD + (size_t)1184 * DM * 2);
           for (int i = gt; i < 96 * DM * 2 / 16; i += NT_) { z1[i] = (u32x4){0u, 0u, 0u, 0u}; z2[i] = (u32x4){0u, 0u, 0u, 0u}; } }
     }
@@ -746,14 +748,14 @@
     transposes_items(P, lds, 0, 17888, blockIdx.x * NWAVES + wave, G * NWAVES, 1, lane);
 }
 
-DI void prenorm_phase(const float* XL, const float* XC, const float* g, const float* scv, bf16_t* XS, float* SS, int G) {
+DI void prenorm_phase(const float* XL, const float* XC, const float* g, const float* scv, bf16_t* XS, u64* SS, bf16_t* XLb, bf16_t* XCb, int G) {
     const int tid = otid(), lane = tid & 63, gw = blockIdx.x * NWAVES + (tid >> 6), NGW = G * NWAVES;
     for (int r0 = gw; r0 < T; r0 += 3 * NGW) {
-        const float* xr[3]; int mi[3], rr[3]; bool ok[3];
+        const float* xr[3]; int mi[3], rr[3]; bool ok[3]; bf16_t* xb[3];
 #pragma unroll
         for (int q = 0; q < 3; ++q) { const int r = r0 + q * NGW; ok[q] = r < T; rr[q] = ok[q] ? r : r0;
             const int b = rr[q] / RPB, w = rr[q] - b * RPB;
-            if (w < CTXL) { xr[q] = XC + (size_t)(b * CTXL + w) * DM; mi[q] = 8; } else { xr[q] = XL + (size_t)(b * SEQ + w - CTXL) * DM; mi[q] = b; } }
+            if (w < CTXL) { xr[q] = XC + (size_t)(b * CTXL + w) * DM; xb[q] = XCb + (size_t)(b * CTXL + w) * DM; mi[q] = 8; } else { xr[q] = XL + (size_t)(b * SEQ + w - CTXL) * DM; xb[q] = XLb + (size_t)(b * SEQ + w - CTXL) * DM; mi[q] = b; } }
         f32x4 v[3][4]; float ss[3];
 #pragma unroll
         for (int q = 0; q < 3; ++q)
@@ -770,31 +772,32 @@
             for (int q = 0; q < 3; ++q) ss[q] += __shfl_xor(ss[q], o);
 #pragma unroll
         for (int q = 0; q < 3; ++q) if (ok[q]) {
-            if (lane == 0) SS[rr[q]] = ss[q];
+            if (lane == 0) SS[rr[q]] = SSQ_FIX(ss[q]);
 #pragma unroll
             for (int j = 0; j < 4; ++j) { const int col = 4 * (lane + 64 * j);
                 const f32x4 gv = *(const f32x4*)(g + col), sc = *(const f32x4*)(scv + (size_t)mi[q] * NMOD + col);
                 const f32x4 o = v[q][j] * gv * (sc + 1.0f);
                 u32x2 w2; w2.x = pk2(o.x, o.y); w2.y = pk2(o.z, o.w);
-                *(u32x2*)(XS + (size_t)rr[q] * DM + col) = w2; } }
-    }
-}
-DI void ctxfix_phase(const float* XCsrc, float* XC, const float* slab, const float* gate, const float* g, const float* scv, bf16_t* XS, float* SS, int G) {
+                *(u32x2*)(XS + (size_t)rr[q] * DM + col) = w2;
+                u32x2 w3; w3.x = pk2(v[q][j].x, v[q][j].y); w3.y = pk2(v[q][j].z, v[q][j].w); *(u32x2*)(xb[q] + col) = w3; } }
+    }
+}
+DI void ctxfix_phase(const bf16_t* XCsrc, bf16_t* XC, const float* slab, const float* gate, const float* g, const float* scv, bf16_t* XS, u64* SS, int G) {
     const int tid = otid(), lane = tid & 63, gw = blockIdx.x * NWAVES + (tid >> 6), NGW = G * NWAVES;
     for (int rc = gw; rc < NB * CTXL; rc += NGW) {
-        const int b = rc >> 8, w = rc & 255, r = b * RPB + w; float* xr = XC + (size_t)rc * DM; const float* xs_ = XCsrc + (size_t)rc * DM;
+        const int b = rc >> 8, w = rc & 255, r = b * RPB + w; bf16_t* xr = XC + (size_t)rc * DM; const bf16_t* xs_ = XCsrc + (size_t)rc * DM;
         f32x4 v[4]; float ss = 0.f;
 #pragma unroll
         for (int j = 0; j < 4; ++j) {
             const float* sp = slab + (size_t)((b * 4 + j) * 4) * 65536 + (size_t)w * 256 + 4 * lane;
             const f32x4 p0 = *(const f32x4*)sp, p1 = *(const f32x4*)(sp + 65536), p2 = *(const f32x4*)(sp + 2 * 65536), p3 = *(const f32x4*)(sp + 3 * 65536);
-            const f32x4 x0 = ((const f32x4*)xs_)[lane + 64 * j], gt4 = *(const f32x4*)(gate + (size_t)8 * NMOD + 4 * (lane + 64 * j));
+            const u32x2 tx = ((const u32x2*)xs_)[lane + 64 * j]; const f32x4 x0 = {bflo(tx.x), bfhi(tx.x), bflo(tx.y), bfhi(tx.y)}, gt4 = *(const f32x4*)(gate + (size_t)8 * NMOD + 4 * (lane + 64 * j));
             v[j] = x0 + gt4 * ((p0 + p1) + (p2 + p3));
             ss += (v[j].x * v[j].x + v[j].y * v[j].y) + (v[j].z * v[j].z + v[j].w * v[j].w); }
-        ss = wave_sum(ss); if (lane == 0) SS[r] = ss;
+        ss = wave_sum(ss); if (lane == 0) SS[r] = SSQ_FIX(ss);
 #pragma unroll
         for (int j = 0; j < 4; ++j) { const int col = 4 * (lane + 64 * j);
-            ((f32x4*)xr)[lane + 64 * j] = v[j];
+            { u32x2 wx; wx.x = pk2(v[j].x, v[j].y); wx.y = pk2(v[j].z, v[j].w); ((u32x2*)xr)[lane + 64 * j] = wx; }
             const f32x4 gv = *(const f32x4*)(g + col), sc = *(const f32x4*)(scv + (size_t)8 * NMOD + col);
             const f32x4 o = v[j] * gv * (sc + 1.0f);
             u32x2 w2; w2.x = pk2(o.x, o.y); w2.y = pk2(o.z, o.w);
@@ -854,7 +857,7 @@
             const bf16_t* up = BUF1 + (size_t)r * 2048 + 1024 + c8;
             const u32x4 zero = {0u, 0u, 0u, 0u};
             const u32x4 uc = *(const u32x4*)up, um = hp ? *(const u32x4*)(up - 2048) : zero, un = hn ? *(const u32x4*)(up + 2048) : zero;
-            const u32x4 bb = __builtin_nontemporal_load((const u32x4*)(BUF1 + (size_t)r * 2048 + c8));
+            const u32x4 bb = *(const u32x4*)(BUF1 + (size_t)r * 2048 + c8);
             u32x4 o;
 #pragma unroll
             for (int q = 0; q < 4; ++q) {
@@ -1018,24 +1021,24 @@
     __syncthreads();
     const XcdBarrier xbar = xcd_barrier_post((unsigned*)(ws + WS_CTL), MISC + 8);
 #define GRID_SYNC() xcd_barrier(xbar)
-    float* XL = P.out; float* XC = (float*)(ws + WS_XC);
+    bf16_t* XL = (bf16_t*)(ws + WS_H); bf16_t* XC = (bf16_t*)(ws + WS_XC);
     const float* MOD = (const float*)(ws + WS_MOD);
-    bf16_t* H = (bf16_t*)(ws + WS_H); bf16_t* BUF1 = (bf16_t*)(ws + WS_BUF1); bf16_t* ACT = (bf16_t*)(ws + WS_ACT);
-
-    bf16_t* XS = (bf16_t*)(ws + WS_XS); float* SS = (float*)(ws + WS_SS);
+    bf16_t* H = (bf16_t*)P.out; bf16_t* BUF1 = (bf16_t*)(ws + WS_BUF1); bf16_t* ACT = (bf16_t*)(ws + WS_ACT);
+
+    bf16_t* XS = (bf16_t*)(ws + WS_XS); u64* SS = (u64*)(ws + WS_SS);
     prologue_phase(P, lds, G);
     if (G > 65535) grid.sync();
     GRID_SYNC();
-    prenorm_phase(P.in[0], P.in[2], P.in[6], MOD + 1 * DM, XS, SS, G);
+    prenorm_phase(P.in[0], P.in[2], P.in[6], MOD + 1 * DM, XS, SS, XL, XC, G);
     shw_phase(ws, lds, blockIdx.x, G, 0, 0, 136); shw_phase(ws, lds, blockIdx.x, G, 1, 0, 356);
     GRID_SYNC();
 
     for (int L = 0; L < 4; ++L) {
         const int kind = L % 3, j = L / 3; const bool latonly = (L == 3);
         const bool latout = (L >= 2);
-        const float* srcL = (L == 0) ? P.in[0] : XL; const float* srcC = (L == 0) ? P.in[2] : XC;
+        const bf16_t* srcL = XL; const bf16_t* srcC = XC;
         const float* modL = MOD + (size_t)L * 9 * NMOD;
-        const float* ssA = SS + (size_t)(2 * L) * T; const float* ssB = SS + (size_t)(2 * L + 1) * T;
+        const u64* ssA = SS + (size_t)(2 * L) * T; const u64* ssB = SS + (size_t)(2 * L + 1) * T;
         const float* shwI = (const float*)(ws + WS_SHWI) + (size_t)L * 9 * 3072; const float* shwU = (const float*)(ws + WS_SHWU) + (size_t)L * 9 * 5632;
         const bf16_t* Wout;
         if (kind == 0) {
@@ -1058,7 +1061,7 @@
         } else {
             bf16_t* QM = (bf16_t*)(ws + WS_ACT);
             bf16_t* CQ = QM + (size_t)T * 1536; bf16_t* CKV = CQ + (size_t)T * 768; bf16_t* KPE = (bf16_t*)(ws + WS_KPE);
-            float* SSQ = SS + (size_t)8 * T; float* SSKV = SS + (size_t)9 * T;
+            u64* SSQ = SS + (size_t)8 * T; u64* SSKV = SS + (size_t)9 * T;
             { pg8::Gemm g{XS, (const bf16_t*)(ws + WS_WD), DM, DM}; pg8::Sched S; S.init(0, 1280, G, blockIdx.x);
               pg8::Epi<pg8::EK_MLAD> E{}; E.O = CQ; E.O2 = CKV; E.O3 = KPE; E.g1 = P.in[21]; E.g2 = P.in[24]; E.ssa = SSQ; E.ssb = SSKV;
               E.cosT = (const float*)(ws + WS_RMC); E.sinT = (const float*)(ws + WS_RMS); E.ss = ssA; E.shw = shwI; E.shwN = 1280;
@@ -1102,16 +1105,18 @@
     const int ftid = otid(), lane = ftid & 63, gw = blockIdx.x * NWAVES + (ftid >> 6), NGW = G * NWAVES;
     for (int r = gw; r < NB * SEQ; r += 2 * NGW) {
         const int r2 = r + NGW; const bool has2 = r2 < NB * SEQ;
-        float* xr = XL + (size_t)r * DM; float* xr2 = XL + (size_t)(has2 ? r2 : r) * DM; f32x4 v[4], v2[4]; float ss = 0.f, ss2 = 0.f;
-#pragma unroll
-        for (int q = 0; q < 4; ++q) { v[q] = __builtin_nontemporal_load((const f32x4*)xr + lane + 64 * q); v2[q] = __builtin_nontemporal_load((const f32x4*)xr2 + lane + 64 * q); }
+        const bf16_t* xr = XL + (size_t)r * DM; const bf16_t* xr2 = XL + (size_t)(has2 ? r2 : r) * DM; f32x4 v[4], v2[4]; float ss = 0.f, ss2 = 0.f;
+#pragma unroll
+        for (int q = 0; q < 4; ++q) { const u32x2 t = ((const u32x2*)xr)[lane + 64 * q], t2 = ((const u32x2*)xr2)[lane + 64 * q];
+            v[q] = (f32x4){bflo(t.x), bfhi(t.x), bflo(t.y), bfhi(t.y)}; v2[q] = (f32x4){bflo(t2.x), bfhi(t2.x), bflo(t2.y), bfhi(t2.y)}; }
 #pragma unroll
         for (int q = 0; q < 4; ++q) { ss += (v[q].x * v[q].x + v[q].y * v[q].y) + (v[q].z * v[q].z + v[q].w * v[q].w); ss2 += (v2[q].x * v2[q].x + v2[q].y * v2[q].y) + (v2[q].z * v2[q].z + v2[q].w * v2[q].w); }
 #pragma unroll
         for (int o = 1; o < 64; o <<= 1) { ss += __shfl_xor(ss, o); ss2 += __shfl_xor(ss2, o); }
         const float rstd = 1.0f / sqrtf(ss * (1.f / DM) + EPS), rstd2 = 1.0f / sqrtf(ss2 * (1.f / DM) + EPS);
-#pragma unroll
-        for (int q = 0; q < 4; ++q) { const f32x4 gv = ((const f32x4*)P.in[27])[lane + 64 * q]; __builtin_nontemporal_store(v[q] * rstd * gv, (f32x4*)xr + lane + 64 * q); if (has2) __builtin_nontemporal_store(v2[q] * rstd2 * gv, (f32x4*)xr2 + lane + 64 * q); }
+        float* orow = P.out + (size_t)r * DM; float* orow2 = P.out + (size_t)(has2 ? r2 : r) * DM;
+#pragma unroll
+        for (int q = 0; q < 4; ++q) { const f32x4 gv = ((const f32x4*)P.in[27])[lane + 64 * q]; ((f32x4*)orow)[lane + 64 * q] = v[q] * rstd * gv; if (has2) ((f32x4*)orow2)[lane + 64 * q] = v2[q] * rstd2 * gv; }
     }
 }
 
```
